# Performance work log

Measured on AMD Instinct MI355X. Metric: run time of the kernel, lower is better.

The kernel has to match this reference:

```python
"""Interleaved hybrid streaming-encoder trunk, DEPTH = 4 layers.

Layer i uses token mixer (i mod 3): 0 = Conformer convolution module,
1 = forgetting attention (FoX), 2 = S5 diagonal complex state-space layer.
Each layer: h <- h + W_out( mixer(W_in RMSNorm(h)) * SiLU(gate) ), where the
single input projection of the layer also emits the SiLU gate path (Mamba-style
widened branch) and there is no separate channel mixer.

Input  x: (BATCH, SEQ, D_MODEL) float32
Output  : (BATCH, SEQ, D_MODEL)
"""
import math
import jax, jax.numpy as jnp
from jax import lax

D_MODEL = 1024
BATCH = 8
SEQ = 2048
DEPTH = 4

N_MIXERS = 3
Q_BLOCK = 128
RMS_EPS = 1e-6
LN_EPS = 1e-5
CONV_WIDTH = D_MODEL
CONV_K = 31
FOX_HEAD_DIM = 64
FOX_HEADS = D_MODEL // FOX_HEAD_DIM
FOX_WIDTH = FOX_HEADS * FOX_HEAD_DIM
SSM_WIDTH = D_MODEL
SSM_GROUP = 16
SSM_GROUPS = SSM_WIDTH // SSM_GROUP
SSM_STATE = 64
DT_MIN = 1e-3
DT_MAX = 1e-1

N_CONV_LAYERS = len(range(0, DEPTH, N_MIXERS))
N_FOX_LAYERS = len(range(1, DEPTH, N_MIXERS))
N_SSM_LAYERS = len(range(2, DEPTH, N_MIXERS))


def rms_norm(x, g):
    xf = x.astype(jnp.float32)
    y = xf * lax.rsqrt(jnp.mean(xf * xf, axis=-1, keepdims=True) + RMS_EPS)
    return (y * g.astype(jnp.float32)).astype(x.dtype)


def head_rms(x, g):
    xf = x.astype(jnp.float32)
    return xf * lax.rsqrt(jnp.mean(xf * xf, axis=-1, keepdims=True) + RMS_EPS) * g.astype(jnp.float32)


def conv_mixer(h, w_in, conv_w, conv_b, ln_g, ln_b, w_out):
    z = h @ w_in
    a, b, gate = jnp.split(z, 3, axis=-1)
    u = a * jax.nn.sigmoid(b)
    u = lax.conv_general_dilated(
        u, conv_w[:, None, :], window_strides=(1,), padding=[(CONV_K - 1, 0)],
        dimension_numbers=("NWC", "WIO", "NWC"), feature_group_count=CONV_WIDTH,
    ) + conv_b
    uf = u.astype(jnp.float32)
    mu = jnp.mean(uf, axis=-1, keepdims=True)
    var = jnp.mean(jnp.square(uf - mu), axis=-1, keepdims=True)
    uf = (uf - mu) * lax.rsqrt(var + LN_EPS) * ln_g.astype(jnp.float32) + ln_b.astype(jnp.float32)
    u = jax.nn.silu(uf).astype(h.dtype) * jax.nn.silu(gate)
    return u @ w_out


def fox_mixer(h, w_in, f_bias, q_g, k_g, w_out):
    bsz, seq, _ = h.shape
    z = h @ w_in
    q, k, v, gate, f_logit = jnp.split(
        z, [FOX_WIDTH, 2 * FOX_WIDTH, 3 * FOX_WIDTH, 4 * FOX_WIDTH], axis=-1)
    shp = (bsz, seq, FOX_HEADS, FOX_HEAD_DIM)
    q = head_rms(q.reshape(shp), q_g)
    k = head_rms(k.reshape(shp), k_g)
    v = v.reshape(shp).astype(jnp.float32)
    log_f = jax.nn.log_sigmoid(f_logit.astype(jnp.float32) + f_bias.astype(jnp.float32))
    cum = jnp.cumsum(log_f, axis=1).transpose(0, 2, 1)
    scale = 1.0 / math.sqrt(FOX_HEAD_DIM)
    outs = []
    for blk in range(seq // Q_BLOCK):
        q0 = blk * Q_BLOCK
        q1 = q0 + Q_BLOCK
        s = jnp.einsum("bqhd,bkhd->bhqk", q[:, q0:q1], k[:, :q1]) * scale
        decay = cum[:, :, q0:q1, None] - cum[:, :, None, :q1]
        causal = jnp.arange(q0, q1)[:, None] >= jnp.arange(q1)[None, :]
        s = jnp.where(causal, s + decay, -jnp.inf)
        p = jax.nn.softmax(s, axis=-1)
        outs.append(jnp.einsum("bhqk,bkhd->bqhd", p, v[:, :q1]))
    o = jnp.concatenate(outs, axis=1).reshape(bsz, seq, FOX_WIDTH).astype(h.dtype)
    o = o * jax.nn.silu(gate)
    return o @ w_out


def _complex_affine_combine(e1, e2):
    a1r, a1i, b1r, b1i = e1
    a2r, a2i, b2r, b2i = e2
    ar = a2r * a1r - a2i * a1i
    ai = a2r * a1i + a2i * a1r
    br = a2r * b1r - a2i * b1i + b2r
    bi = a2r * b1i + a2i * b1r + b2i
    return (ar, ai, br, bi)


def ssm_mixer(h, w_in, log_dt, a_re, a_im, b_re, b_im, c_re, c_im, d_skip, w_glu, b_glu, w_out):
    bsz, seq, _ = h.shape
    f32 = jnp.float32
    z = h @ w_in
    u, gate = jnp.split(z, 2, axis=-1)
    uf = u.astype(f32)
    a_re = a_re.astype(f32)
    a_im = a_im.astype(f32)
    dt = jnp.exp(log_dt.astype(f32))[:, None]
    mag = jnp.exp(a_re * dt)
    ang = a_im * dt
    abar_re = mag * jnp.cos(ang)
    abar_im = mag * jnp.sin(ang)
    den = a_re * a_re + a_im * a_im
    nr = abar_re - 1.0
    ni = abar_im
    zr = ((nr * a_re + ni * a_im) / den)[..., None]
    zi = ((ni * a_re - nr * a_im) / den)[..., None]
    b_re = b_re.astype(f32)
    b_im = b_im.astype(f32)
    bb_re = zr * b_re - zi * b_im
    bb_im = zr * b_im + zi * b_re
    ug = uf.reshape(bsz, seq, SSM_GROUPS, SSM_GROUP)
    bu_re = jnp.einsum("bsgc,gpc->sbgp", ug, bb_re)
    bu_im = jnp.einsum("bsgc,gpc->sbgp", ug, bb_im)
    ar_t = jnp.broadcast_to(abar_re, (seq, 1, SSM_GROUPS, SSM_STATE))
    ai_t = jnp.broadcast_to(abar_im, (seq, 1, SSM_GROUPS, SSM_STATE))
    _, _, xr, xi = lax.associative_scan(
        _complex_affine_combine, (ar_t, ai_t, bu_re, bu_im), axis=0)
    y = (jnp.einsum("sbgp,gcp->bsgc", xr, c_re.astype(f32))
         - jnp.einsum("sbgp,gcp->bsgc", xi, c_im.astype(f32)))
    y = y.reshape(bsz, seq, SSM_WIDTH) + d_skip.astype(f32) * uf
    g = jax.nn.gelu(y)
    y = g * jax.nn.sigmoid(g @ w_glu.astype(f32) + b_glu.astype(f32))
    y = y.astype(h.dtype) * jax.nn.silu(gate)
    return y @ w_out


def setup_inputs(seed: int = 0) -> dict:
    key = jax.random.key(seed)
    ks = jax.random.split(key, 32)
    nrm = jax.random.normal
    D = D_MODEL
    x = nrm(ks[0], (BATCH, SEQ, D), jnp.float32)
    norm_g = 1.0 + 0.02 * nrm(ks[1], (DEPTH, D), jnp.float32)
    a_w_in = nrm(ks[2], (N_CONV_LAYERS, D, 3 * CONV_WIDTH), jnp.float32) * D ** -0.5
    a_conv_w = nrm(ks[3], (N_CONV_LAYERS, CONV_K, CONV_WIDTH), jnp.float32) * CONV_K ** -0.5
    a_conv_b = 0.02 * nrm(ks[4], (N_CONV_LAYERS, CONV_WIDTH), jnp.float32)
    a_ln_g = 1.0 + 0.02 * nrm(ks[5], (N_CONV_LAYERS, CONV_WIDTH), jnp.float32)
    a_ln_b = 0.02 * nrm(ks[6], (N_CONV_LAYERS, CONV_WIDTH), jnp.float32)
    a_w_out = nrm(ks[7], (N_CONV_LAYERS, CONV_WIDTH, D), jnp.float32) * CONV_WIDTH ** -0.5
    b_w_in = nrm(ks[8], (N_FOX_LAYERS, D, 4 * FOX_WIDTH + FOX_HEADS), jnp.float32) * D ** -0.5
    b_f_bias = jax.random.uniform(ks[9], (N_FOX_LAYERS, FOX_HEADS), jnp.float32, 1.0, 5.0)
    b_q_norm = 1.0 + 0.02 * nrm(ks[10], (N_FOX_LAYERS, FOX_HEAD_DIM), jnp.float32)
    b_k_norm = 1.0 + 0.02 * nrm(ks[11], (N_FOX_LAYERS, FOX_HEAD_DIM), jnp.float32)
    b_w_out = nrm(ks[12], (N_FOX_LAYERS, FOX_WIDTH, D), jnp.float32) * FOX_WIDTH ** -0.5
    G, P, Cg = SSM_GROUPS, SSM_STATE, SSM_GROUP
    c_w_in = nrm(ks[13], (N_SSM_LAYERS, D, 2 * SSM_WIDTH), jnp.float32) * D ** -0.5
    c_log_dt = jax.random.uniform(ks[14], (N_SSM_LAYERS, G), jnp.float32,
                                  math.log(DT_MIN), math.log(DT_MAX))
    c_a_re = -0.5 + 0.01 * nrm(ks[15], (N_SSM_LAYERS, G, P), jnp.float32)
    c_a_im = (jnp.pi * jnp.arange(P, dtype=jnp.float32))[None, None, :] \
        + 0.01 * nrm(ks[16], (N_SSM_LAYERS, G, P), jnp.float32)
    c_b_re = nrm(ks[17], (N_SSM_LAYERS, G, P, Cg), jnp.float32) * (2 * Cg) ** -0.5
    c_b_im = nrm(ks[18], (N_SSM_LAYERS, G, P, Cg), jnp.float32) * (2 * Cg) ** -0.5
    c_c_re = nrm(ks[19], (N_SSM_LAYERS, G, Cg, P), jnp.float32) * 0.5
    c_c_im = nrm(ks[20], (N_SSM_LAYERS, G, Cg, P), jnp.float32) * 0.5
    c_d = nrm(ks[21], (N_SSM_LAYERS, SSM_WIDTH), jnp.float32)
    c_w_glu = nrm(ks[22], (N_SSM_LAYERS, SSM_WIDTH, SSM_WIDTH), jnp.float32) * SSM_WIDTH ** -0.5
    c_b_glu = 0.02 * nrm(ks[23], (N_SSM_LAYERS, SSM_WIDTH), jnp.float32)
    c_w_out = nrm(ks[24], (N_SSM_LAYERS, SSM_WIDTH, D), jnp.float32) * SSM_WIDTH ** -0.5
    return {
        "x": x, "norm_g": norm_g,
        "a_w_in": a_w_in, "a_conv_w": a_conv_w, "a_conv_b": a_conv_b,
        "a_ln_g": a_ln_g, "a_ln_b": a_ln_b, "a_w_out": a_w_out,
        "b_w_in": b_w_in, "b_f_bias": b_f_bias, "b_q_norm": b_q_norm,
        "b_k_norm": b_k_norm, "b_w_out": b_w_out,
        "c_w_in": c_w_in, "c_log_dt": c_log_dt, "c_a_re": c_a_re, "c_a_im": c_a_im,
        "c_b_re": c_b_re, "c_b_im": c_b_im, "c_c_re": c_c_re, "c_c_im": c_c_im,
        "c_d": c_d, "c_w_glu": c_w_glu, "c_b_glu": c_b_glu, "c_w_out": c_w_out,
    }


def reference(x, norm_g,
              a_w_in, a_conv_w, a_conv_b, a_ln_g, a_ln_b, a_w_out,
              b_w_in, b_f_bias, b_q_norm, b_k_norm, b_w_out,
              c_w_in, c_log_dt, c_a_re, c_a_im, c_b_re, c_b_im, c_c_re, c_c_im,
              c_d, c_w_glu, c_b_glu, c_w_out):
    h = x
    for layer in range(DEPTH):
        kind = layer % N_MIXERS
        j = layer // N_MIXERS
        hn = rms_norm(h, norm_g[layer])
        if kind == 0:
            y = conv_mixer(hn, a_w_in[j], a_conv_w[j], a_conv_b[j], a_ln_g[j], a_ln_b[j], a_w_out[j])
        elif kind == 1:
            y = fox_mixer(hn, b_w_in[j], b_f_bias[j], b_q_norm[j], b_k_norm[j], b_w_out[j])
        else:
            y = ssm_mixer(hn, c_w_in[j], c_log_dt[j], c_a_re[j], c_a_im[j], c_b_re[j], c_b_im[j],
                          c_c_re[j], c_c_im[j], c_d[j], c_w_glu[j], c_b_glu[j], c_w_out[j])
        h = h + y
    return h
```

## Files before the change

kernel.hip:

```cpp
#include <hip/hip_runtime.h>
#include <hip/hip_cooperative_groups.h>
#include <cstdio>
#include <cstdint>
#include <cmath>
namespace cg = cooperative_groups;

constexpr int BATCH = 8, SEQ = 2048, DMODEL = 1024, MTOK = BATCH * SEQ;
constexpr int CONV_K = 31, NHEADS = 16, HDIM = 64, NGRP = 64, NST = 64, CGRP = 16;
constexpr float RMS_EPS = 1e-6f, LN_EPS = 1e-5f, LOG2E = 1.4426950408889634f;

namespace pg8 {
#define PG8_LAS __attribute__((address_space(3)))
typedef unsigned short bf16_t;
typedef short bf16x8 __attribute__((ext_vector_type(8)));
typedef float f32x4 __attribute__((ext_vector_type(4)));
typedef unsigned u32x4 __attribute__((ext_vector_type(4)));
constexpr int BM = 256, BK = 64, HALF = 128, HTB = HALF * BK * 2  , STAGE_BYTES = 8 * HTB, NXCD = 8, WGM = 8;

__host__ __device__ __forceinline__ int lds_byte(int r, int c) { const int st = (r >> 4) * 2 + (c >> 5), rr = r & 15, cc = c & 31, ob = rr * 64 + cc * 2; return st * 1024 + (ob ^ (((ob >> 9) & 1) << 5)); }
__host__ __device__ __forceinline__ void stage_rc(int b, int& R, int& C) { const int st = b / 1024, sb = b % 1024, swz = sb ^ (((sb >> 9) & 1) << 5); R = (st >> 1) * 16 + swz / 64; C = (st & 1) * 32 + (swz % 64) / 2; }
__host__ __device__ __forceinline__ int perm32(int rho) { const int n = rho >> 4, i = rho & 15; return 8 * (i >> 2) + 4 * n + (i & 3); }

struct Unit { int pm, pn; };
struct Gemm { const bf16_t* A; const bf16_t* Bt; int M, N, K; };

struct StaticOrder {
    int nM, nN, nwg, G, c;
    __host__ __device__ void init(int M, int N, int G_, int c_) { nM = M / BM; nN = N / BM; nwg = nM * nN; G = G_; c = c_; }
    __host__ __device__ bool next(int i, Unit& u) const {
        const long L = (long)i * G + c; if (L >= nwg) return false;
        int wgid = (int)L; { const int q = nwg / NXCD, r = nwg % NXCD, xcd = wgid % NXCD, off = wgid / NXCD; wgid = (xcd < r ? xcd * (q + 1) : r * (q + 1) + (xcd - r) * q) + off; }
        const int nig = WGM * nN, gid = wgid / nig, fm = gid * WGM, gsz = (nM - fm) < WGM ? (nM - fm) : WGM;
        u.pm = fm + ((wgid % nig) % gsz); u.pn = (wgid % nig) / gsz; return true;
    }
    __device__ __forceinline__ void a_ready(const Unit&) const {}
    __device__ __forceinline__ void done(const Unit&) const {}
};
__device__ __forceinline__ unsigned cvt_pk_bf16(float lo, float hi) { unsigned r; asm volatile("v_cvt_pk_bf16_f32 %0, %1, %2" : "=v"(r) : "v"(lo), "v"(hi)); return r; }
typedef float f32x2 __attribute__((ext_vector_type(2)));
typedef unsigned u32x2 __attribute__((ext_vector_type(2)));
__device__ __forceinline__ float sigm(float x) { return __builtin_amdgcn_rcpf(1.0f + __builtin_amdgcn_exp2f(-1.4426950408889634f * x)); }
__device__ __forceinline__ float silu(float x) { return x * sigm(x); }
__device__ __forceinline__ float bflo(unsigned w) { return __uint_as_float(w << 16); }
__device__ __forceinline__ float bfhi(unsigned w) { return __uint_as_float(w & 0xffff0000u); }
__device__ __forceinline__ void row_scales(float (&sc)[2][4], const float* P, int row0, int fq) {
#pragma unroll
    for (int ai = 0; ai < 2; ++ai)
#pragma unroll
        for (int m = 0; m < 4; ++m) { const f32x4 p = *(const f32x4*)(P + (size_t)(row0 + ai * HALF + m * 16) * 16 + 4 * fq);
            float s = (p[0] + p[1]) + (p[2] + p[3]); s += __shfl_xor(s, 16); s += __shfl_xor(s, 32);
            sc[ai][m] = rsqrtf(s * (1.0f / 1024.0f) + 1e-6f); }
}
struct EpiConvIn {
    static constexpr bool PERM = true, AFTER_DRAIN = false;
    const float* P; bf16_t* U; bf16_t* SG;
    __device__ __forceinline__ void operator()(const f32x4 (&acc)[2][2][4][2], const Unit& u, int wr, int wc, int fr, int fq) const {
        const int row0 = u.pm * BM + wr * 64 + fr; float sc[2][4]; row_scales(sc, P, row0, fq);
        if (u.pn < 8) {
            bf16_t* base = U + u.pn * 128 + wc * 32 + 8 * fq;
#pragma unroll
            for (int ai = 0; ai < 2; ++ai)
#pragma unroll
                for (int m = 0; m < 4; ++m) { const float s = sc[ai][m];
                    const f32x4 a0 = acc[ai][0][m][0] * s, a1 = acc[ai][0][m][1] * s, b0 = acc[ai][1][m][0] * s, b1 = acc[ai][1][m][1] * s; u32x4 w;
                    w.x = cvt_pk_bf16(a0[0] * sigm(b0[0]), a0[1] * sigm(b0[1])); w.y = cvt_pk_bf16(a0[2] * sigm(b0[2]), a0[3] * sigm(b0[3]));
                    w.z = cvt_pk_bf16(a1[0] * sigm(b1[0]), a1[1] * sigm(b1[1])); w.w = cvt_pk_bf16(a1[2] * sigm(b1[2]), a1[3] * sigm(b1[3]));
                    *(u32x4*)(base + (size_t)(row0 + ai * HALF + m * 16) * 1024) = w; }
        } else {
            bf16_t* base = SG + (u.pn - 8) * 256 + wc * 32 + 8 * fq;
#pragma unroll
            for (int ai = 0; ai < 2; ++ai)
#pragma unroll
                for (int m = 0; m < 4; ++m) { const float s = sc[ai][m];
#pragma unroll
                    for (int bj = 0; bj < 2; ++bj) { const f32x4 v0 = acc[ai][bj][m][0] * s, v1 = acc[ai][bj][m][1] * s; u32x4 w;
                        w.x = cvt_pk_bf16(silu(v0[0]), silu(v0[1])); w.y = cvt_pk_bf16(silu(v0[2]), silu(v0[3])); w.z = cvt_pk_bf16(silu(v1[0]), silu(v1[1])); w.w = cvt_pk_bf16(silu(v1[2]), silu(v1[3]));
                        *(u32x4*)(base + (size_t)(row0 + ai * HALF + m * 16) * 1024 + bj * HALF) = w; } }
        }
    }
};
struct EpiFoxIn {
    static constexpr bool PERM = true, AFTER_DRAIN = false;
    const float* P; bf16_t* Q; bf16_t* K; bf16_t* V; bf16_t* SG; const float* qg; const float* kg;
    __device__ __forceinline__ void operator()(const f32x4 (&acc)[2][2][4][2], const Unit& u, int wr, int wc, int fr, int fq) const {
        const int row0 = u.pm * BM + wr * 64 + fr; float sc[2][4]; row_scales(sc, P, row0, fq);
        const int sec = u.pn >> 2, colb = (4 * (u.pn & 3) + wc) * 64 + 8 * fq;
        if (sec < 2) {
            const float* g = sec == 0 ? qg : kg; bf16_t* dst = (sec == 0 ? Q : K) + colb; const float post = sec == 0 ? 0.125f * 1.4426950408889634f : 1.0f;
            f32x4 gv[2][2];
#pragma unroll
            for (int bj = 0; bj < 2; ++bj)
#pragma unroll
                for (int n = 0; n < 2; ++n) gv[bj][n] = *(const f32x4*)(g + 32 * bj + 8 * fq + 4 * n);
#pragma unroll
            for (int ai = 0; ai < 2; ++ai)
#pragma unroll
                for (int m = 0; m < 4; ++m) { const float s = sc[ai][m]; f32x4 x[2][2]; float ss = 0.f;
#pragma unroll
                    for (int bj = 0; bj < 2; ++bj)
#pragma unroll
                        for (int n = 0; n < 2; ++n) { x[bj][n] = acc[ai][bj][m][n] * s; ss += (x[bj][n][0] * x[bj][n][0] + x[bj][n][1] * x[bj][n][1]) + (x[bj][n][2] * x[bj][n][2] + x[bj][n][3] * x[bj][n][3]); }
                    ss += __shfl_xor(ss, 16); ss += __shfl_xor(ss, 32);
                    const float r = rsqrtf(ss * (1.0f / 64.0f) + 1e-6f) * post;
#pragma unroll
                    for (int bj = 0; bj < 2; ++bj) { const f32x4 y0 = x[bj][0] * gv[bj][0] * r, y1 = x[bj][1] * gv[bj][1] * r; u32x4 w;
                        w.x = cvt_pk_bf16(y0[0], y0[1]); w.y = cvt_pk_bf16(y0[2], y0[3]); w.z = cvt_pk_bf16(y1[0], y1[1]); w.w = cvt_pk_bf16(y1[2], y1[3]);
                        *(u32x4*)(dst + (size_t)(row0 + ai * HALF + m * 16) * 1024 + 32 * bj) = w; } }
        } else {
            bf16_t* dst = (sec == 2 ? V : SG) + colb;
#pragma unroll
            for (int ai = 0; ai < 2; ++ai)
#pragma unroll
                for (int m = 0; m < 4; ++m) { const float s = sc[ai][m];
#pragma unroll
                    for (int bj = 0; bj < 2; ++bj) { f32x4 v0 = acc[ai][bj][m][0] * s, v1 = acc[ai][bj][m][1] * s;
                        if (sec == 3) { v0 = (f32x4){silu(v0[0]), silu(v0[1]), silu(v0[2]), silu(v0[3])}; v1 = (f32x4){silu(v1[0]), silu(v1[1]), silu(v1[2]), silu(v1[3])}; }
                        u32x4 w; w.x = cvt_pk_bf16(v0[0], v0[1]); w.y = cvt_pk_bf16(v0[2], v0[3]); w.z = cvt_pk_bf16(v1[0], v1[1]); w.w = cvt_pk_bf16(v1[2], v1[3]);
                        *(u32x4*)(dst + (size_t)(row0 + ai * HALF + m * 16) * 1024 + 32 * bj) = w; } }
        }
    }
};
struct EpiSsmIn {
    static constexpr bool PERM = true, AFTER_DRAIN = false;
    const float* P; bf16_t* U; bf16_t* SG;
    __device__ __forceinline__ void operator()(const f32x4 (&acc)[2][2][4][2], const Unit& u, int wr, int wc, int fr, int fq) const {
        const int row0 = u.pm * BM + wr * 64 + fr; float sc[2][4]; row_scales(sc, P, row0, fq);
        const bool gate = u.pn >= 4; bf16_t* dst = (gate ? SG : U) + (u.pn & 3) * 256 + wc * 32 + 8 * fq;
#pragma unroll
        for (int ai = 0; ai < 2; ++ai)
#pragma unroll
            for (int m = 0; m < 4; ++m) { const float s = sc[ai][m];
#pragma unroll
                for (int bj = 0; bj < 2; ++bj) { f32x4 v0 = acc[ai][bj][m][0] * s, v1 = acc[ai][bj][m][1] * s;
                    if (gate) { v0 = (f32x4){silu(v0[0]), silu(v0[1]), silu(v0[2]), silu(v0[3])}; v1 = (f32x4){silu(v1[0]), silu(v1[1]), silu(v1[2]), silu(v1[3])}; }
                    u32x4 w; w.x = cvt_pk_bf16(v0[0], v0[1]); w.y = cvt_pk_bf16(v0[2], v0[3]); w.z = cvt_pk_bf16(v1[0], v1[1]); w.w = cvt_pk_bf16(v1[2], v1[3]);
                    *(u32x4*)(dst + (size_t)(row0 + ai * HALF + m * 16) * 1024 + bj * HALF) = w; } }
    }
};
struct EpiOut {
    static constexpr bool PERM = true, AFTER_DRAIN = false;
    bf16_t* hb; float* P; float* out; int last;
    __device__ __forceinline__ void operator()(const f32x4 (&acc)[2][2][4][2], const Unit& u, int wr, int wc, int fr, int fq) const {
        const int row0 = u.pm * BM + wr * 64 + fr, col0 = u.pn * BM + wc * 32 + 8 * fq;
#pragma unroll
        for (int ai = 0; ai < 2; ++ai)
#pragma unroll
            for (int m = 0; m < 4; ++m) { const int row = row0 + ai * HALF + m * 16; float ss = 0.f;
#pragma unroll
                for (int bj = 0; bj < 2; ++bj) { const size_t off = (size_t)row * 1024 + col0 + bj * HALF;
                    const u32x4 r = *(const u32x4*)(hb + off);
                    const f32x4 h0 = (f32x4){bflo(r.x), bfhi(r.x), bflo(r.y), bfhi(r.y)} + acc[ai][bj][m][0], h1 = (f32x4){bflo(r.z), bfhi(r.z), bflo(r.w), bfhi(r.w)} + acc[ai][bj][m][1];
                    if (last) { __builtin_nontemporal_store(h0, (f32x4*)(out + off)); __builtin_nontemporal_store(h1, (f32x4*)(out + off + 4)); }
                    else { ss += ((h0[0] * h0[0] + h0[1] * h0[1]) + (h0[2] * h0[2] + h0[3] * h0[3])) + ((h1[0] * h1[0] + h1[1] * h1[1]) + (h1[2] * h1[2] + h1[3] * h1[3]));
                        u32x4 w; w.x = cvt_pk_bf16(h0[0], h0[1]); w.y = cvt_pk_bf16(h0[2], h0[3]); w.z = cvt_pk_bf16(h1[0], h1[1]); w.w = cvt_pk_bf16(h1[2], h1[3]); *(u32x4*)(hb + off) = w; } }
                if (!last) { ss += __shfl_xor(ss, 16); ss += __shfl_xor(ss, 32); if (fq == 0) P[(size_t)row * 16 + 4 * u.pn + wc] = ss; } }
    }
};
struct EpiGlu {
    static constexpr bool PERM = true, AFTER_DRAIN = false;
    const bf16_t* G; const bf16_t* SG; const float* bias; bf16_t* Y;
    __device__ __forceinline__ void operator()(const f32x4 (&acc)[2][2][4][2], const Unit& u, int wr, int wc, int fr, int fq) const {
        const int row0 = u.pm * BM + wr * 64 + fr, col0 = u.pn * BM + wc * 32 + 8 * fq;
        f32x4 bv[2][2];
#pragma unroll
        for (int bj = 0; bj < 2; ++bj)
#pragma unroll
            for (int n = 0; n < 2; ++n) bv[bj][n] = *(const f32x4*)(bias + col0 + bj * HALF + 4 * n);
#pragma unroll
        for (int ai = 0; ai < 2; ++ai)
#pragma unroll
            for (int m = 0; m < 4; ++m)
#pragma unroll
                for (int bj = 0; bj < 2; ++bj) { const size_t off = (size_t)(row0 + ai * HALF + m * 16) * 1024 + col0 + bj * HALF;
                    const u32x4 gq = *(const u32x4*)(G + off), sq = *(const u32x4*)(SG + off);
                    const f32x4 t0 = acc[ai][bj][m][0] + bv[bj][0], t1 = acc[ai][bj][m][1] + bv[bj][1]; u32x4 w;
                    w.x = cvt_pk_bf16(bflo(gq.x) * sigm(t0[0]) * bflo(sq.x), bfhi(gq.x) * sigm(t0[1]) * bfhi(sq.x));
                    w.y = cvt_pk_bf16(bflo(gq.y) * sigm(t0[2]) * bflo(sq.y), bfhi(gq.y) * sigm(t0[3]) * bfhi(sq.y));
                    w.z = cvt_pk_bf16(bflo(gq.z) * sigm(t1[0]) * bflo(sq.z), bfhi(gq.z) * sigm(t1[1]) * bfhi(sq.z));
                    w.w = cvt_pk_bf16(bflo(gq.w) * sigm(t1[2]) * bflo(sq.w), bfhi(gq.w) * sigm(t1[3]) * bfhi(sq.w));
                    *(u32x4*)(Y + off) = w; }
    }
};

template <class Epi, class Sched, bool ALIGN_EPI = false, bool SP2 = false>
__device__ __forceinline__ void gemm_phase(PG8_LAS unsigned char* lds, const Gemm g, const Sched& S, const Epi& E, const int tid) {
    const int wid = __builtin_amdgcn_readfirstlane(tid >> 6), lane = tid & 63, wr = wid >> 2, wc = wid & 3, fr = lane & 15, fq = lane >> 4;
    const int K = g.K, nt = K / BK;
    unsigned voffA[2], voffB[2];
#pragma unroll
    for (int i = 0; i < 2; ++i) { int R, C; stage_rc(tid * 16 + i * 8192, R, C); const int Rb = Epi::PERM ? ((R & ~31) + perm32(R & 31)) : R;
        voffA[i] = (unsigned)(R * K + C) * 2u; voffB[i] = (unsigned)(Rb * K + C) * 2u; }
    const size_t kstep = (size_t)(BK * 2);
    const size_t hstep = (size_t)HALF * K * 2;
    const size_t tstep = 2 * hstep;
    const unsigned ldsw = (unsigned)wid * 1024u;
    const int aoff = lds_byte(wr * 64 + fr, fq * 8), boff = lds_byte(wc * 32 + fr, fq * 8);
#define PG8_SA(b, h) (((b) * 2 + (h)) * HTB)
#define PG8_SB(b, h) ((4 + (b) * 2 + (h)) * HTB)
#define PG8_STAGE(bufoff, gbase, voff) do { _Pragma("unroll") for (int _i = 0; _i < 2; ++_i) \
        __builtin_amdgcn_global_load_lds((const unsigned*)((const char*)(gbase) + (voff)[_i]), (PG8_LAS unsigned*)(lds + (bufoff) + ldsw + _i * 8192), 16, 0, 0); } while (0)
#define PG8_LDA(dst, b, h) do { _Pragma("unroll") for (int m = 0; m < 4; ++m) _Pragma("unroll") for (int k = 0; k < 2; ++k) dst[m][k] = *(const PG8_LAS bf16x8*)(lds + PG8_SA(b, h) + aoff + m * 2048 + k * 1024); } while (0)
#define PG8_LDB(dst, b, h) do { _Pragma("unroll") for (int n = 0; n < 2; ++n) _Pragma("unroll") for (int k = 0; k < 2; ++k) dst[n][k] = *(const PG8_LAS bf16x8*)(lds + PG8_SB(b, h) + boff + n * 2048 + k * 1024); } while (0)
#define PG8_MMA(ai, bj, At, Bt) do { __builtin_amdgcn_s_setprio(1); _Pragma("unroll") for (int m = 0; m < 4; ++m) _Pragma("unroll") for (int n = 0; n < 2; ++n) _Pragma("unroll") for (int k = 0; k < 2; ++k) \
        acc[ai][bj][m][n] = __builtin_amdgcn_mfma_f32_16x16x32_bf16(Bt[n][k], At[m][k], acc[ai][bj][m][n], 0, 0, 0); __builtin_amdgcn_s_setprio(0); } while (0)
#define PG8_WAIT_V(n) asm volatile("s_waitcnt vmcnt(" #n ")" ::: "memory")
#define PG8_WAIT_L(n) asm volatile("s_waitcnt lgkmcnt(" #n ")" ::: "memory")
#define PG8_BAR __builtin_amdgcn_s_barrier()
#define PG8_SCHED __builtin_amdgcn_sched_barrier(0)
    Unit cur, nxt; int ui = 0;
    if (!S.next(0, cur)) return;
    f32x4 acc[2][2][4][2];
#pragma unroll
    for (int a = 0; a < 2; ++a)
#pragma unroll
        for (int b = 0; b < 2; ++b)
#pragma unroll
            for (int m = 0; m < 4; ++m)
#pragma unroll
                for (int n = 0; n < 2; ++n) acc[a][b][m][n] = (f32x4){0.f, 0.f, 0.f, 0.f};
    bf16x8 At[4][2], B0[2][2], B1[2][2];
    const char* cA = (const char*)g.A + (size_t)cur.pm * tstep; const char* cB = (const char*)g.Bt + (size_t)cur.pn * tstep;
    S.a_ready(cur);
    if constexpr (SP2) {
        PG8_STAGE(PG8_SB(0, 0), cB, voffB); PG8_STAGE(PG8_SB(0, 1), cB + hstep, voffB); PG8_STAGE(PG8_SA(0, 0), cA, voffA); PG8_STAGE(PG8_SA(0, 1), cA + hstep, voffA);
        if (wr == 1) PG8_BAR;
        PG8_WAIT_V(2); PG8_BAR;
        PG8_STAGE(PG8_SB(1, 0), cB + kstep, voffB); PG8_STAGE(PG8_SA(1, 0), cA + kstep, voffA); PG8_STAGE(PG8_SB(1, 1), cB + hstep + kstep, voffB);
        PG8_WAIT_V(6); PG8_BAR;
    } else {
        PG8_STAGE(PG8_SB(0, 0), cB, voffB); PG8_STAGE(PG8_SA(0, 0), cA, voffA); PG8_STAGE(PG8_SB(0, 1), cB + hstep, voffB); PG8_STAGE(PG8_SA(0, 1), cA + hstep, voffA);
        if (wr == 1) PG8_BAR;
        PG8_WAIT_V(4); PG8_BAR;
        PG8_STAGE(PG8_SB(1, 0), cB + kstep, voffB); PG8_STAGE(PG8_SA(1, 0), cA + kstep, voffA); PG8_STAGE(PG8_SB(1, 1), cB + hstep + kstep, voffB);
        PG8_WAIT_V(6); PG8_BAR;
    }
    for (;;) {
        const bool has_next = S.next(ui + 1, nxt);
        const char* nA = has_next ? (const char*)g.A + (size_t)nxt.pm * tstep : cA; const char* nB = has_next ? (const char*)g.Bt + (size_t)nxt.pn * tstep : cB;
        for (int t = 0; t < nt; t += 2) {
            const bool last = (t == nt - 2);
            const char* a1 = cA + (size_t)(t + 1) * kstep;
            const char* a2 = last ? nA : cA + (size_t)(t + 2) * kstep; const char* b2 = last ? nB : cB + (size_t)(t + 2) * kstep;
            const char* a3 = a2 + kstep; const char* b3 = b2 + kstep;
            if (last && has_next) S.a_ready(nxt);
            if constexpr (SP2) {
            PG8_LDB(B0, 0, 0); PG8_LDB(B1, 0, 1); PG8_SCHED; PG8_LDA(At, 0, 0); PG8_STAGE(PG8_SA(1, 1), a1 + hstep, voffA);
            PG8_WAIT_V(8); PG8_WAIT_L(0); PG8_BAR; PG8_MMA(0, 0, At, B0); PG8_MMA(0, 1, At, B1); PG8_BAR; PG8_SCHED;
            PG8_LDA(At, 0, 1); PG8_STAGE(PG8_SB(0, 0), b2, voffB); PG8_STAGE(PG8_SB(0, 1), b2 + hstep, voffB); PG8_STAGE(PG8_SA(0, 0), a2, voffA);
            PG8_WAIT_V(8); PG8_WAIT_L(0); PG8_BAR; PG8_MMA(1, 0, At, B0); PG8_MMA(1, 1, At, B1); PG8_BAR; PG8_SCHED;
            PG8_LDB(B0, 1, 0); PG8_LDB(B1, 1, 1); PG8_SCHED; PG8_LDA(At, 1, 0); PG8_STAGE(PG8_SA(0, 1), a2 + hstep, voffA);
            PG8_WAIT_V(8); PG8_WAIT_L(0); PG8_BAR; PG8_MMA(0, 0, At, B0); PG8_MMA(0, 1, At, B1); PG8_BAR; PG8_SCHED;
            PG8_LDA(At, 1, 1); PG8_STAGE(PG8_SB(1, 0), b3, voffB); PG8_STAGE(PG8_SB(1, 1), b3 + hstep, voffB); PG8_STAGE(PG8_SA(1, 0), a3, voffA);
            PG8_WAIT_V(8); PG8_WAIT_L(0); PG8_BAR; PG8_MMA(1, 0, At, B0); PG8_MMA(1, 1, At, B1); PG8_BAR; PG8_SCHED;
            } else {
            PG8_LDB(B0, 0, 0); PG8_SCHED; PG8_LDA(At, 0, 0); PG8_STAGE(PG8_SA(1, 1), a1 + hstep, voffA);
            PG8_WAIT_L(8); PG8_BAR; PG8_WAIT_L(0); PG8_MMA(0, 0, At, B0); PG8_BAR; PG8_SCHED;
            PG8_LDB(B1, 0, 1); PG8_STAGE(PG8_SB(0, 0), b2, voffB);
            PG8_BAR; PG8_WAIT_L(0); PG8_MMA(0, 1, At, B1); PG8_BAR;
            PG8_LDA(At, 0, 1); PG8_STAGE(PG8_SA(0, 0), a2, voffA);
            PG8_BAR; PG8_WAIT_L(0); PG8_MMA(1, 0, At, B0); PG8_BAR; PG8_SCHED;
            PG8_STAGE(PG8_SB(0, 1), b2 + hstep, voffB);
            PG8_WAIT_V(6); PG8_BAR; PG8_MMA(1, 1, At, B1); PG8_BAR;
            PG8_LDB(B0, 1, 0); PG8_SCHED; PG8_LDA(At, 1, 0); PG8_STAGE(PG8_SA(0, 1), a2 + hstep, voffA);
            PG8_WAIT_L(8); PG8_BAR; PG8_WAIT_L(0); PG8_MMA(0, 0, At, B0); PG8_BAR; PG8_SCHED;
            PG8_LDB(B1, 1, 1); PG8_STAGE(PG8_SB(1, 0), b3, voffB);
            PG8_BAR; PG8_WAIT_L(0); PG8_MMA(0, 1, At, B1); PG8_BAR;
            PG8_LDA(At, 1, 1); PG8_STAGE(PG8_SA(1, 0), a3, voffA);
            PG8_BAR; PG8_WAIT_L(0); PG8_MMA(1, 0, At, B0); PG8_BAR; PG8_SCHED;
            PG8_STAGE(PG8_SB(1, 1), b3 + hstep, voffB);
            PG8_WAIT_V(6); PG8_BAR; PG8_MMA(1, 1, At, B1); PG8_BAR;
            }
        }
        if constexpr (ALIGN_EPI) { if (wr == 0) PG8_BAR; }
        if constexpr (!Epi::AFTER_DRAIN) { E(acc, cur, wr, wc, fr, fq); S.done(cur); }
        if (!has_next) break;
#pragma unroll
        for (int a = 0; a < 2; ++a)
#pragma unroll
            for (int b = 0; b < 2; ++b)
#pragma unroll
                for (int m = 0; m < 4; ++m)
#pragma unroll
                    for (int n = 0; n < 2; ++n) acc[a][b][m][n] = (f32x4){0.f, 0.f, 0.f, 0.f};
        cur = nxt; cA = nA; cB = nB; ++ui;
        if constexpr (ALIGN_EPI) { if (wr == 1) PG8_BAR; }
    }
    PG8_WAIT_V(0);
    if constexpr (!ALIGN_EPI) { if (wr == 0) PG8_BAR; }
    PG8_BAR;
    if constexpr (Epi::AFTER_DRAIN) { E.fused(acc, cur, wr, wc, fr, fq, lds, wid, lane); S.done(cur); }
#undef PG8_SA
#undef PG8_SB
#undef PG8_STAGE
#undef PG8_LDA
#undef PG8_LDB
#undef PG8_MMA
#undef PG8_WAIT_V
#undef PG8_WAIT_L
#undef PG8_BAR
#undef PG8_SCHED
}
}
#include <hip/hip_bf16.h>
#include <cmath>
namespace attn_body {
using bf16=__hip_bfloat16;
using bf16x8=__attribute__((ext_vector_type(8)))short;
using s16x4=__attribute__((ext_vector_type(4)))short;
using f32x16=__attribute__((ext_vector_type(16)))float;
using u32x4=__attribute__((ext_vector_type(4)))unsigned;
constexpr int BATCH=8,NHEAD=16,SEQ=2048,D=64,DM=NHEAD*D;
constexpr int NW=8,QBLK=32,QB=QBLK*NW,KVBLK=64,NQB=SEQ/QB;
constexpr int ATTN_PITCH=DM, ATTN_UNIT_ROWS=QB;
__device__ __forceinline__ int crow(int r,int hi){return (r&3)+8*(r>>2)+4*hi;}
#define SBAR() __builtin_amdgcn_sched_barrier(0)
__device__ __forceinline__ void cmask(f32x16&p0,f32x16&p1,int jb,int qrel,int hi){
  const float NEG=-INFINITY; int kb=64*jb+4*hi;
  #pragma unroll
  for(int r=0;r<16;++r){int kv=kb+(r&3)+8*(r>>2); if(kv>qrel)p0[r]=NEG; if(kv+32>qrel)p1[r]=NEG;}
}

constexpr int NSLOT=3, SLOTB=8192;
constexpr int LDS_K=0, LDS_V=NSLOT*SLOTB, LDS_WS=2*NSLOT*SLOTB, LDS_OST=LDS_WS+NW*64*4, LDS_CK=LDS_OST+NW*4096, LDS_BYTES=LDS_CK+SEQ*8;
constexpr float C2=0.125f*1.4426950408889634f;
__device__ __forceinline__ void glds16(const void*gsrc,unsigned lds_dst){unsigned keep;
  asm volatile("s_mov_b32 %0, m0\n\ts_mov_b32 m0, %2\n\ts_nop 0\n\tglobal_load_lds_dwordx4 %1, off\n\ts_mov_b32 m0, %0":"=&s"(keep):"v"(gsrc),"s"(lds_dst):"memory");}
__device__ __forceinline__ float max3f(float a,float b,float c){float r;asm("v_max3_f32 %0, %1, %2, %3":"=v"(r):"v"(a),"v"(b),"v"(c));return r;}
__device__ __forceinline__ float max2f(float a,float b){float r;asm("v_max_f32_e32 %0, %1, %2":"=v"(r):"v"(a),"v"(b));return r;}
__device__ __forceinline__ float fadd_s(float a,float b){float r;asm("v_add_f32_e32 %0, %1, %2":"=v"(r):"v"(a),"v"(b));return r;}
__device__ __forceinline__ float fsub_s(float a,float b){float r;asm("v_sub_f32_e32 %0, %1, %2":"=v"(r):"v"(a),"v"(b));return r;}
typedef float f32x2_t __attribute__((ext_vector_type(2))); typedef __bf16 bf16x2_t __attribute__((ext_vector_type(2)));
__device__ __forceinline__ unsigned cvtpk_s(float lo,float hi){f32x2_t v={lo,hi};bf16x2_t b=__builtin_convertvector(v,bf16x2_t);return __builtin_bit_cast(unsigned,b);}
#define WAIT_BAR(N) asm volatile("s_waitcnt vmcnt(" #N ") lgkmcnt(0)\n\ts_barrier":::"memory")

__device__ __forceinline__ void qkt(f32x16&p0,f32x16&p1,const char*Kslot,const bf16x8*qr,int r32,int hi){
  const char*kb=Kslot+hi*1024+r32*16;
  #pragma unroll
  for(int d0=0;d0<4;++d0){
    const bf16x8 b0=*reinterpret_cast<const bf16x8*>(kb+d0*2048);
    const bf16x8 b1=*reinterpret_cast<const bf16x8*>(kb+d0*2048+512);
    p0=__builtin_amdgcn_mfma_f32_32x32x16_bf16(b0,qr[d0],p0,0,0,0);p1=__builtin_amdgcn_mfma_f32_32x32x16_bf16(b1,qr[d0],p1,0,0,0);}
}
typedef __attribute__((address_space(3))) const char* lds_cptr;
typedef short v4i16_t __attribute__((ext_vector_type(4)));
__device__ __forceinline__ void kload8(bf16x8*kf,lds_cptr kp){
  kf[0]=*(const __attribute__((address_space(3))) bf16x8*)(kp);      kf[1]=*(const __attribute__((address_space(3))) bf16x8*)(kp+512);
  kf[2]=*(const __attribute__((address_space(3))) bf16x8*)(kp+2048); kf[3]=*(const __attribute__((address_space(3))) bf16x8*)(kp+2560);
  kf[4]=*(const __attribute__((address_space(3))) bf16x8*)(kp+4096); kf[5]=*(const __attribute__((address_space(3))) bf16x8*)(kp+4608);
  kf[6]=*(const __attribute__((address_space(3))) bf16x8*)(kp+6144); kf[7]=*(const __attribute__((address_space(3))) bf16x8*)(kp+6656);
}
__device__ __forceinline__ void kload2(bf16x8*kf,lds_cptr kp,int j){ kf[2*j]=*(const __attribute__((address_space(3))) bf16x8*)(kp+j*2048); kf[2*j+1]=*(const __attribute__((address_space(3))) bf16x8*)(kp+j*2048+512); }
__device__ __forceinline__ s16x4 vtr(lds_cptr p){ return __builtin_bit_cast(s16x4,__builtin_amdgcn_ds_read_tr16_b64_v4i16((__attribute__((address_space(3))) v4i16_t*)p)); }
__device__ __forceinline__ float rowmax(const f32x16&p0,const f32x16&p1){
  float a=max3f(p0[0],p0[1],p1[0]),b=max3f(p0[2],p0[3],p1[1]);a=max3f(a,p1[2],p1[3]);
  #pragma unroll
  for(int r=4;r<16;r+=4){a=max3f(a,p0[r],p0[r+1]);b=max3f(b,p0[r+2],p0[r+3]);a=max3f(a,p1[r],p1[r+1]);b=max3f(b,p1[r+2],p1[r+3]);}
  const float m=max2f(a,b);
  auto rr=__builtin_amdgcn_permlane32_swap(__float_as_uint(m),__float_as_uint(m),false,false);
  return max2f(__uint_as_float(rr[0]),__uint_as_float(rr[1]));
}
__device__ __forceinline__ void pv(f32x16*o,int vb,bf16x8 pa0,bf16x8 pa1,bf16x8 pa2,bf16x8 pa3){
  #pragma unroll
  for(int d0=0;d0<2;++d0){s16x4 lo[4],hi[4];
    #pragma unroll
    for(int ks=0;ks<4;++ks){
      asm volatile("ds_read_b64_tr_b16 %0,%1 offset:%c2":"=&v"(lo[ks]):"v"(vb),"i"(d0*4096+ks*1024):"memory");
      asm volatile("ds_read_b64_tr_b16 %0,%1 offset:%c2":"=&v"(hi[ks]):"v"(vb),"i"(d0*4096+ks*1024+512):"memory");}
    asm volatile("s_waitcnt lgkmcnt(0)":::"memory");SBAR();
    #define PK(k) (bf16x8){lo[k][0],lo[k][1],lo[k][2],lo[k][3],hi[k][0],hi[k][1],hi[k][2],hi[k][3]}
    o[d0]=__builtin_amdgcn_mfma_f32_32x32x16_bf16(pa0,PK(0),o[d0],0,0,0);
    o[d0]=__builtin_amdgcn_mfma_f32_32x32x16_bf16(pa1,PK(1),o[d0],0,0,0);
    o[d0]=__builtin_amdgcn_mfma_f32_32x32x16_bf16(pa2,PK(2),o[d0],0,0,0);
    o[d0]=__builtin_amdgcn_mfma_f32_32x32x16_bf16(pa3,PK(3),o[d0],0,0,0);
    #undef PK
  }
}

typedef __attribute__((address_space(3))) const float* lds_fptr;
typedef float f32x4_t __attribute__((ext_vector_type(4)));
typedef unsigned u32x2_t __attribute__((ext_vector_type(2)));
__device__ __forceinline__ unsigned bfr(float f){ const unsigned u=__float_as_uint(f); return (u+0x7fffu+((u>>16)&1u))>>16; }
__device__ __forceinline__ void split3(float v,unsigned&h,unsigned&m,unsigned&l){ h=bfr(v); const float r=v-__uint_as_float(h<<16); m=bfr(r); const float r2=r-__uint_as_float(m<<16); l=bfr(r2); }
__device__ __forceinline__ bf16x8 kxfrag(lds_cptr p){ const u32x2_t w=*(const __attribute__((address_space(3))) u32x2_t*)p; const u32x4 f={w[0],w[1],0xBF80BF80u,0u}; return __builtin_bit_cast(bf16x8,f); }
__device__ __forceinline__ bf16x8 mkqx(float mh,int hi){ unsigned h,m,l; split3(mh,h,m,l); u32x4 f={0x3F803F80u,0x3F80u|(h<<16),m|(l<<16),0u}; if(hi)f=u32x4{0u,0u,0u,0u}; return __builtin_bit_cast(bf16x8,f); }
#ifndef ATTN_STORE16
#define ATTN_STORE16(p,v) (*(u32x4*)(p)=(v))
#endif
template<int THRL> __device__ __forceinline__ void attn_unit(int b,int h,int qb,const bf16*Q,const bf16*__restrict__ K,const bf16*__restrict__ V,const bf16*__restrict__ SG,bf16*O,char*shm,const int tid_in,const bool pre,const bool nxt,const float bref){
  int tid=tid_in; asm volatile("":"+v"(tid));
  const int lane=tid&63,r32=lane&31,hi=lane>>5; const int wid=__builtin_amdgcn_readfirstlane(tid>>6);
  const long rowbase=(long)b*SEQ; const int q0=qb*QB;
  const bf16*Qw=Q+(rowbase+q0+wid*QBLK)*DM+h*D;
  const bf16*Kh=K+rowbase*DM+h*D,*Vh=V+rowbase*DM+h*D;
  const unsigned lds0=(unsigned)(uintptr_t)shm;
  float*wsf=(float*)(shm+LDS_WS)+wid*64;
  const bf16*ksrc=Kh+(long)lane*DM+wid*8;
  const bf16*vsrc=Vh+(long)(16*(wid&3)+(lane>>2))*DM+(wid>>2)*32+(lane&3)*8;
  const unsigned kdst=lds0+LDS_K+wid*1024, vdst=lds0+LDS_V+wid*1024;
  #define DMA_K(t,slot) glds16(ksrc+(long)(t)*KVBLK*DM,(unsigned)__builtin_amdgcn_readfirstlane(kdst+(slot)))
  #define DMA_V(t,slot) glds16(vsrc+(long)(t)*KVBLK*DM,(unsigned)__builtin_amdgcn_readfirstlane(vdst+(slot)))
  const int vb0=(int)(lds0+LDS_V)+((lane>>4)&1)*32+(lane&3)*8+(4*hi+((lane&15)>>2))*64;
  const char*Kbase=shm+LDS_K; bf16x8 kf[8];
  const lds_cptr shm3=(lds_cptr)shm; const lds_cptr kxp=shm3+LDS_CK+r32*8; const lds_cptr kp0=shm3+LDS_K+hi*1024+r32*16; const lds_cptr vp0=shm3+LDS_V+((lane>>4)&1)*32+(lane&3)*8+(4*hi+((lane&15)>>2))*64;
  const int NT=(q0+QB)/KVBLK;
  if(!pre){DMA_K(0,0);DMA_V(0,0);DMA_K(1,SLOTB);}
  bf16x8 qr[4];
  #pragma unroll
  for(int d0=0;d0<4;++d0)qr[d0]=*reinterpret_cast<const bf16x8*>(&Qw[(long)r32*DM+d0*16+hi*8]);
  float l_reg=0.f;f32x16 o[2];o[0]=f32x16{};o[1]=f32x16{};
  const int qrel=wid*QBLK+r32;
  #define CMASK(P0,P1,t) do{int jb_=(t)-(NT-4); if(jb_>=0)cmask(P0,P1,jb_,qrel,hi);}while(0)
  f32x16 pA0,pA1,pB0,pB1;
  int sl_prev=0,sl_cur=0,sl_next=SLOTB;
  #define ROT() do{sl_prev=sl_cur;sl_cur=sl_next;sl_next=(sl_next==(NSLOT-1)*SLOTB)?0:sl_next+SLOTB;}while(0)
  if(!pre){DMA_K(2,2*SLOTB);}
  WAIT_BAR(3);
  float mref; { const u32x2_t w=*(const __attribute__((address_space(3))) u32x2_t*)(shm3+LDS_CK+(q0+wid*QBLK+r32)*8); mref=(__uint_as_float(w[0]<<16)+__uint_as_float(w[0]&0xffff0000u))+__uint_as_float(w[1]<<16)+bref; }
  const bf16x8 qx=mkqx(mref,hi); const f32x16 zero16=f32x16{};
  pA0=__builtin_amdgcn_mfma_f32_32x32x16_bf16(kxfrag(kxp),qx,zero16,0,0,0); pA1=__builtin_amdgcn_mfma_f32_32x32x16_bf16(kxfrag(kxp+256),qx,zero16,0,0,0);
  qkt(pA0,pA1,Kbase,qr,r32,hi);asm volatile("s_nop 15\n\ts_nop 7":"+v"(pA0),"+v"(pA1));CMASK(pA0,pA1,0);
  _Pragma("unroll") for(int r=0;r<16;++r){pA0[r]=__builtin_amdgcn_exp2f(pA0[r]);pA1[r]=__builtin_amdgcn_exp2f(pA1[r]);}
  WAIT_BAR(0);
  DMA_K(3,0);DMA_V(1,SLOTB);
  ROT();
  kload8(kf,kp0+sl_cur);
  WAIT_BAR(2);
  s16x4 vlo[8],vhi[8]; u32x4 pw0,pw1,pw2,pw3;
  #define PKW(P,B) cvtpk_s(P[B],P[B+1])
  #define PAF(k) __builtin_bit_cast(bf16x8,pw##k)
  #define VFR(i) (bf16x8){vlo[i][0],vlo[i][1],vlo[i][2],vlo[i][3],vhi[i][0],vhi[i][1],vhi[i][2],vhi[i][3]}
  #define PIN(x) asm volatile("":"+v"(x))
  #define MX3(a,b,c) __builtin_fmaxf(__builtin_fmaxf((a),(b)),(c))
  #define GAPA(MF,A0,A1,A2,A3,W0,W1,PW) do{ MF; sacc+=A0; sacc+=A1; sacc+=A2; sacc+=A3; PIN(sacc); W0; W1; PIN(PW); SBAR(); }while(0)
  #define EX(v) __builtin_amdgcn_exp2f(v)
  #define GAPB(MF,X,B) do{ MF; X[B]=EX(X[B]); X[B+1]=EX(X[B+1]); X[B+2]=EX(X[B+2]); X[B+3]=EX(X[B+3]); PIN(X); SBAR(); }while(0)
  #define VRD(i) do{ vlo[i]=vtr(vp_+(((i)>>2)*4096+((i)&3)*1024)); vhi[i]=vtr(vp_+(((i)>>2)*4096+((i)&3)*1024+512)); }while(0)
  #define KRD(G,j) do{ if(G){ kload2(kf,kp0+sl_next,j); SBAR(); } }while(0)
  #define STEP(C0,C1,P0,P1,t,GK,GV,GL) do{ SBAR(); \
    const lds_cptr vp_=vp0+sl_prev; \
    C0=__builtin_amdgcn_mfma_f32_32x32x16_bf16(kxfrag(kxp+(t)*512),qx,zero16,0,0,0); C1=__builtin_amdgcn_mfma_f32_32x32x16_bf16(kxfrag(kxp+(t)*512+256),qx,zero16,0,0,0); SBAR(); \
    VRD(0); SBAR(); float sacc=(P0[0]+P0[1]); \
    GAPA(C0=__builtin_amdgcn_mfma_f32_32x32x16_bf16(kf[0],qr[0],C0,0,0,0), P0[2],P0[3],P0[4],P0[5],     pw0[0]=PKW(P0,0), pw0[1]=PKW(P0,2), pw0); \
    VRD(4); SBAR(); GAPA(C1=__builtin_amdgcn_mfma_f32_32x32x16_bf16(kf[1],qr[0],C1,0,0,0), P0[6],P0[7],P0[8],P0[9],     pw0[2]=PKW(P0,4), pw0[3]=PKW(P0,6), pw0); \
    VRD(1); SBAR(); GAPA(C0=__builtin_amdgcn_mfma_f32_32x32x16_bf16(kf[2],qr[1],C0,0,0,0),   P0[10],P0[11],P0[12],P0[13], pw1[0]=PKW(P0,8), pw1[1]=PKW(P0,10), pw1); \
    VRD(5); SBAR(); GAPA(C1=__builtin_amdgcn_mfma_f32_32x32x16_bf16(kf[3],qr[1],C1,0,0,0),   P0[14],P0[15],P1[0],P1[1],   pw1[2]=PKW(P0,12),pw1[3]=PKW(P0,14), pw1); \
    VRD(2); SBAR(); GAPA(C0=__builtin_amdgcn_mfma_f32_32x32x16_bf16(kf[4],qr[2],C0,0,0,0),   P1[2],P1[3],P1[4],P1[5],     pw2[0]=PKW(P1,0), pw2[1]=PKW(P1,2), pw2); \
    VRD(6); SBAR(); GAPA(C1=__builtin_amdgcn_mfma_f32_32x32x16_bf16(kf[5],qr[2],C1,0,0,0),   P1[6],P1[7],P1[8],P1[9],     pw2[2]=PKW(P1,4), pw2[3]=PKW(P1,6), pw2); \
    VRD(3); SBAR(); GAPA(C0=__builtin_amdgcn_mfma_f32_32x32x16_bf16(kf[6],qr[3],C0,0,0,0),   P1[10],P1[11],P1[12],P1[13], pw3[0]=PKW(P1,8), pw3[1]=PKW(P1,10), pw3); \
    VRD(7); SBAR(); GAPA(C1=__builtin_amdgcn_mfma_f32_32x32x16_bf16(kf[7],qr[3],C1,0,0,0),   P1[14],P1[15],0.f,0.f,       pw3[2]=PKW(P1,12),pw3[3]=PKW(P1,14), pw3); \
    l_reg+=sacc; \
    if(GK){DMA_K((t)+3,sl_cur);} if(GV){DMA_V((t)+1,sl_next);} \
    CMASK(C0,C1,t); \
    SBAR(); \
    GAPB(o[0]=__builtin_amdgcn_mfma_f32_32x32x16_bf16(PAF(0),VFR(0),o[0],0,0,0), C0,0); \
    GAPB(o[1]=__builtin_amdgcn_mfma_f32_32x32x16_bf16(PAF(0),VFR(4),o[1],0,0,0), C0,4); \
    KRD(GL,0); GAPB(o[0]=__builtin_amdgcn_mfma_f32_32x32x16_bf16(PAF(1),VFR(1),o[0],0,0,0), C0,8); \
    KRD(GL,1); GAPB(o[1]=__builtin_amdgcn_mfma_f32_32x32x16_bf16(PAF(1),VFR(5),o[1],0,0,0), C0,12); \
    KRD(GL,2); GAPB(o[0]=__builtin_amdgcn_mfma_f32_32x32x16_bf16(PAF(2),VFR(2),o[0],0,0,0), C1,0); \
    KRD(GL,3); GAPB(o[1]=__builtin_amdgcn_mfma_f32_32x32x16_bf16(PAF(2),VFR(6),o[1],0,0,0), C1,4); \
    GAPB(o[0]=__builtin_amdgcn_mfma_f32_32x32x16_bf16(PAF(3),VFR(3),o[0],0,0,0), C1,8); \
    GAPB(o[1]=__builtin_amdgcn_mfma_f32_32x32x16_bf16(PAF(3),VFR(7),o[1],0,0,0), C1,12); \
    }while(0)
  int t=1;
  #undef CMASK
  #define CMASK(P0,P1,t) do{}while(0)
  for(;t+5<NT;t+=2){
    STEP(pB0,pB1,pA0,pA1,t,true,true,true);     WAIT_BAR(2); ROT();
    STEP(pA0,pA1,pB0,pB1,t+1,true,true,true);   WAIT_BAR(2); ROT();
  }
  #undef CMASK
  #define CMASK(P0,P1,t) do{int jb_=(t)-(NT-4); if(jb_>=0)cmask(P0,P1,jb_,qrel,hi);}while(0)
  #define ENDW(tt) do{ if((tt)+3<NT){WAIT_BAR(2);} else if((tt)+2<NT){WAIT_BAR(1);} else {WAIT_BAR(0);} }while(0)
  for(;t+1<NT;t+=2){
    STEP(pB0,pB1,pA0,pA1,t,(t+3<NT),(t+1<NT),(t+1<NT));       ENDW(t);   ROT();
    STEP(pA0,pA1,pB0,pB1,t+1,(t+4<NT),(t+2<NT),(t+2<NT));     ENDW(t+1); ROT();
  }
  STEP(pB0,pB1,pA0,pA1,NT-1,false,false,false);
  u32x4 sgv[4]; { const bf16*SGw=SG+(rowbase+q0+wid*QBLK)*DM+h*D;
    #pragma unroll
    for(int i=0;i<4;++i) sgv[i]=*(const u32x4*)(SGw+(long)(i*8+(lane>>3))*DM+(lane&7)*8); }
  SBAR();
  { float sacc=pB0[0]+pB0[1]; _Pragma("unroll") for(int r=2;r<16;++r)sacc+=pB0[r]; _Pragma("unroll") for(int r=0;r<16;++r)sacc+=pB1[r]; l_reg+=sacc;
    pw0=(u32x4){PKW(pB0,0),PKW(pB0,2),PKW(pB0,4),PKW(pB0,6)};pw1=(u32x4){PKW(pB0,8),PKW(pB0,10),PKW(pB0,12),PKW(pB0,14)};pw2=(u32x4){PKW(pB1,0),PKW(pB1,2),PKW(pB1,4),PKW(pB1,6)};pw3=(u32x4){PKW(pB1,8),PKW(pB1,10),PKW(pB1,12),PKW(pB1,14)};
    SBAR(); pv(o,vb0+sl_cur,PAF(0),PAF(1),PAF(2),PAF(3)); }
  asm volatile("s_waitcnt lgkmcnt(0)\n\ts_barrier":::"memory");
  if(nxt){DMA_K(0,0);DMA_V(0,0);DMA_K(1,SLOTB);DMA_K(2,2*SLOTB);}
  #undef PKW
  #undef PAF
  #undef VFR
  #undef PIN
  #undef MX3
  #undef GAPA
  #undef GAPB
  #undef EX
  #undef VRD
  #undef KRD
  #undef STEP
  #undef ENDW
  {auto rr=__builtin_amdgcn_permlane32_swap(__float_as_uint(l_reg),__float_as_uint(l_reg),false,false);l_reg=__uint_as_float(rr[0])+__uint_as_float(rr[1]);}
  if(hi==0)wsf[32+r32]=l_reg;asm volatile("s_waitcnt lgkmcnt(0)":::"memory");
  float rli[16];
  #pragma unroll
  for(int r=0;r<16;++r)rli[r]=__builtin_amdgcn_rcpf(wsf[32+crow(r,hi)]);
  bf16*Ow=O+(rowbase+q0+wid*QBLK)*DM+h*D;
  { bf16*stg=(bf16*)(shm+LDS_OST)+wid*2048;
    #pragma unroll
    for(int r=0;r<16;++r){const int orow=crow(r,hi);
      #pragma unroll
      for(int d0=0;d0<2;++d0)stg[orow*64+d0*32+r32]=__float2bfloat16(o[d0][r]*rli[r]);}
    asm volatile("s_waitcnt lgkmcnt(0)":::"memory");
    #pragma unroll
    for(int i=0;i<4;++i){const int row=i*8+(lane>>3),ch=lane&7; u32x4 v=*(const u32x4*)(stg+row*64+ch*8); const u32x4 g=sgv[i];
      #pragma unroll
      for(int e=0;e<4;++e){ const float lo=__uint_as_float(v[e]<<16)*__uint_as_float(g[e]<<16), hh=__uint_as_float(v[e]&0xffff0000u)*__uint_as_float(g[e]&0xffff0000u); v[e]=cvtpk_s(lo,hh); }
      ATTN_STORE16(Ow+(long)row*DM+ch*8,v);} }
  asm volatile("s_waitcnt lgkmcnt(0)":::"memory");
  #undef DMA_K
  #undef DMA_V
  #undef CMASK
  #undef ROT
}
constexpr int ATTN_LDS_BYTES=LDS_BYTES;
struct AttnTensors { const bf16* Q; const bf16* K; const bf16* V; const bf16* SG; bf16* O; const float* cumloc; const float* ctot; const float* qg; const float* kg; };
struct AttnUnit { int bh; int qb; };
struct StaticOrder {
  int vcu, G;
  __device__ __forceinline__ explicit StaticOrder(int grid,int block):vcu((grid%8==0)?(block%8)*(grid/8)+block/8:block),G(grid){}
  __device__ __forceinline__ bool next(int i,AttnUnit&u)const{
    if(G==256){ if(i>=4)return false; const int s=vcu&1; u.bh=vcu>>1; u.qb=(i==0)?s:(i==1)?7-s:(i==2)?3-s:4+s; return true; }
    const int id=vcu+i*G; if(id>=BATCH*NHEAD*NQB)return false; u.bh=id/NQB; u.qb=id%NQB; return true; }
  __device__ __forceinline__ void a_ready(const AttnUnit&)const{}
  __device__ __forceinline__ void done(const AttnUnit&)const{}
};
template<class Sched,int THRL=8> __device__ __forceinline__ void attn_phase(char*lds,const AttnTensors&T,const Sched&S,const int tid){
  AttnUnit u,un; int cur_bh=-1; bool pre=false; bool has=S.next(0,u);
  float bref; { float gq=fabsf(T.qg[tid&63]),gk=fabsf(T.kg[tid&63]);
    #pragma unroll
    for(int o=1;o<64;o<<=1){ gq=fmaxf(gq,__shfl_xor(gq,o)); gk=fmaxf(gk,__shfl_xor(gk,o)); }
    bref=8.0f*1.4426950408889634f*gq*gk+1.0f; }
  for(int i=0;has;++i){ S.a_ready(u); const bool hasn=S.next(i+1,un); const bool nxt=hasn&&un.bh==u.bh;
    if(u.bh!=cur_bh){ cur_bh=u.bh;
      int tq=tid; asm volatile("":"+v"(tq));
      const int b_=u.bh/NHEAD,h_=u.bh%NHEAD,l_=tq&31,c_=tq>>4;
      float v=T.ctot[(size_t)(b_*(SEQ/64)+l_)*16+h_];
      #pragma unroll
      for(int o=1;o<32;o<<=1){ const float nn=__shfl_up(v,o,32); if(l_>=o)v+=nn; }
      const float pre=__shfl(v,(c_+31)&31,32); const float base=(c_==0)?0.f:pre;
      const f32x4_t cl=*(const f32x4_t*)(T.cumloc+((size_t)u.bh)*SEQ+4*tq);
      { u32x4 w0,w1; unsigned h_,m_,l_;
        split3(-(cl[0]+base),h_,m_,l_); w0[0]=h_|(m_<<16); w0[1]=l_|0xBF800000u; split3(-(cl[1]+base),h_,m_,l_); w0[2]=h_|(m_<<16); w0[3]=l_|0xBF800000u;
        split3(-(cl[2]+base),h_,m_,l_); w1[0]=h_|(m_<<16); w1[1]=l_|0xBF800000u; split3(-(cl[3]+base),h_,m_,l_); w1[2]=h_|(m_<<16); w1[3]=l_|0xBF800000u;
        *(u32x4*)(lds+LDS_CK+32*tq)=w0; *(u32x4*)(lds+LDS_CK+32*tq+16)=w1; }
      asm volatile("s_waitcnt vmcnt(0) lgkmcnt(0)\n\ts_barrier":::"memory"); }
    attn_unit<THRL>(u.bh/NHEAD,u.bh%NHEAD,u.qb,T.Q,T.K,T.V,T.SG,T.O,lds,tid,pre,nxt,bref); S.done(u); pre=nxt; u=un; has=hasn; }
}
#undef SBAR
#undef WAIT_BAR
}
#define LAS __attribute__((address_space(3)))
typedef unsigned short bf16_t;
typedef short bf16x8_t __attribute__((ext_vector_type(8)));
typedef float f32x4 __attribute__((ext_vector_type(4)));
typedef float f32x2 __attribute__((ext_vector_type(2)));
typedef unsigned u32x4 __attribute__((ext_vector_type(4)));
constexpr int NWAVES = 8;
constexpr int RING_BYTES = 131072, LDS_BYTES = 147456, MISC_OFF = LDS_BYTES - 256;
static_assert(attn_body::LDS_BYTES <= RING_BYTES, "attention scratch must fit the ring region");
constexpr size_t MiB = 1u << 20;
constexpr size_t WS_P = 1 * MiB, WS_CUMLOC = 2 * MiB, WS_CTOT = 3 * MiB, WS_SSM = 4 * MiB, WS_W = 16 * MiB, WS_HB = 52 * MiB;
constexpr size_t WS_B1 = 84 * MiB, WS_B2 = 116 * MiB, WS_B3 = 148 * MiB, WS_B4 = 180 * MiB, WS_Y = 212 * MiB, WS_END = 244 * MiB;
constexpr int W_C0IN = 0, W_C0OUT = 3072, W_FIN = 4096, W_FF = 8192, W_FOUT = 8448, W_SIN = 9472, W_SGLU = 11520, W_SOUT = 12544, W_C1IN = 13568, W_C1OUT = 16640, W_ROWS = 17664;
static_assert(WS_W + (size_t)W_ROWS * 2048 <= WS_HB, "weights fit");

__device__ __forceinline__ unsigned f2bf_(float f) { unsigned u = __builtin_bit_cast(unsigned, f); return (u + 0x7fffu + ((u >> 16) & 1u)) >> 16; }
__device__ __forceinline__ unsigned pk2(float lo, float hi) { return f2bf_(lo) | (f2bf_(hi) << 16); }
__device__ __forceinline__ float wave_sum(float v) {
#pragma unroll
    for (int o = 1; o < 64; o <<= 1) v += __shfl_xor(v, o);
    return v;
}
#define GAS __attribute__((address_space(1)))
#define RLX_AGENT __ATOMIC_RELAXED, __HIP_MEMORY_SCOPE_AGENT
#define LDS_WAIT() asm volatile("s_waitcnt lgkmcnt(0)" ::: "memory")
#define VM_WAIT() asm volatile("s_waitcnt vmcnt(0)" ::: "memory")
#define XB_TMO      128
#define XB_XCNT(j)  (256  + 64 * (j))
#define XB_XSUB(j)  (1280 + 64 * (j))
#define XB_XGEN(j)  (2304 + 64 * (j))
#define XB_TOP      3328
#define XB_TOPGEN   3392
#define XCD_BAR_WORDS 3456
#define XB_SPIN_CAP (1u << 18)

__device__ __forceinline__ unsigned xb_ld(unsigned* p)              { return __hip_atomic_load(p, __ATOMIC_RELAXED, __HIP_MEMORY_SCOPE_AGENT); }
__device__ __forceinline__ unsigned xb_add(unsigned* p, unsigned v) { return __hip_atomic_fetch_add(p, v, __ATOMIC_RELAXED, __HIP_MEMORY_SCOPE_AGENT); }
__device__ __forceinline__ unsigned xb_xcc_id() { return (unsigned)__builtin_amdgcn_s_getreg((3 << 11) | 20) & 0xFu; }
#define XB_SPIN(cond, bar) do { unsigned _sp = 0; while (cond) { __builtin_amdgcn_s_sleep(1); \
    if ((++_sp & 255u) == 0u) { if (xb_ld(&(bar)[XB_TMO])) break; if (_sp > XB_SPIN_CAP) { atomicAdd(&(bar)[XB_TMO], 1u); break; } } } } while (0)

struct XcdBarrier {
    unsigned* bar; unsigned x;
    volatile LAS unsigned* st;
};

__device__ __forceinline__ XcdBarrier xcd_barrier_post(unsigned* bar, volatile LAS unsigned* st, const int tid) {
    XcdBarrier b; b.bar = bar; b.x = xb_xcc_id(); b.st = st;
    if (tid == 0) (void)xb_add(&bar[XB_XCNT(b.x)], 1u);
    return b;
}
__device__ __forceinline__ void xcd_barrier_complete(unsigned* bar, unsigned x, unsigned& nloc, unsigned& nx) {
    const unsigned G = gridDim.x * gridDim.y * gridDim.z;
    unsigned sum, cnt, mine, sp = 0u;
    for (;;) {
        sum = 0u; cnt = 0u; mine = 0u;
#pragma unroll
        for (unsigned j = 0; j < 16; ++j) { const unsigned c = xb_ld(&bar[XB_XCNT(j)]); sum += c; cnt += (c > 0u) ? 1u : 0u; mine = (j == x) ? c : mine; }
        if (sum == G) break;
        __builtin_amdgcn_s_sleep(1);
        if ((++sp & 255u) == 0u) { if (xb_ld(&bar[XB_TMO])) break; if (sp > XB_SPIN_CAP) { atomicAdd(&bar[XB_TMO], 1u); break; } }
    }
    nloc = mine > 0u ? mine : 1u; nx = cnt > 0u ? cnt : 1u;
}

__device__ __forceinline__ void xcd_barrier(const XcdBarrier& b, const int tid) {
    asm volatile("s_waitcnt vmcnt(0)" ::: "memory");
    __syncthreads();
    if (tid == 0) {
        unsigned* bar = b.bar;
        __builtin_amdgcn_s_waitcnt(0);
        unsigned nloc = b.st[0], nx = b.st[1];
        if (nloc == 0u) { xcd_barrier_complete(bar, b.x, nloc, nx); b.st[0] = nloc; b.st[1] = nx; }
        const unsigned old = xb_add(&bar[XB_XSUB(b.x)], 1u);
        const unsigned gen = old / nloc;
        if (old + 1u == (gen + 1u) * nloc) {
            __builtin_amdgcn_fence(__ATOMIC_RELEASE, "agent");
            asm volatile("s_waitcnt vmcnt(0)" ::: "memory");
            const unsigned og = xb_add(&bar[XB_TOP], 1u);
            const unsigned tg = og / nx;
            if (og + 1u == (tg + 1u) * nx) xb_add(&bar[XB_TOPGEN], 1u);
            else XB_SPIN(xb_ld(&bar[XB_TOPGEN]) == tg, bar);
            __builtin_amdgcn_fence(__ATOMIC_ACQUIRE, "agent");
            xb_add(&bar[XB_XGEN(b.x)], 1u);
            asm volatile("s_waitcnt vmcnt(0)" ::: "memory");
        } else {
            XB_SPIN(xb_ld(&bar[XB_XGEN(b.x)]) == gen, bar);
            __builtin_amdgcn_fence(__ATOMIC_ACQUIRE, "agent");
            asm volatile("s_waitcnt vmcnt(0)" ::: "memory");
        }
    }
    __syncthreads();
}

__device__ __forceinline__ int lane_id_fresh() { int r; asm volatile("v_mbcnt_lo_u32_b32 %0, -1, 0\n\tv_mbcnt_hi_u32_b32 %0, -1, %0" : "=v"(r)); return r; }
struct Args { const float* in[25]; float* out; unsigned char* ws; int ph_lo, ph_hi; };

__device__ __forceinline__ int dst_row32(int s, int mode) {
    if (mode == 1) { if (s < 1024) return 256 * (s >> 7) + (s & 127); if (s < 2048) { const int t = s - 1024; return 256 * (t >> 7) + 128 + (t & 127); } return s; }
    if (mode == 2) { const int sec = s >> 10, hd = (s & 1023) >> 6, bj = (s & 63) >> 5, e = s & 31; return 1024 * sec + 256 * (hd >> 2) + 128 * bj + 32 * (hd & 3) + e; }
    return s;
}
__device__ __forceinline__ void p0_transpose_item(const float* W, int ldw, int N, const float* gain, bf16_t* WT, int mode, int item, int lane) {
    const int nblk = N / 64, kb = item / nblk, nb = item % nblk, k0 = 64 * kb, n0 = 64 * nb, q = lane >> 4, nn = lane & 15;
    f32x4 v[16]; f32x4 gk[4];
    const float* src = W + (size_t)(k0 + 16 * q) * ldw + n0 + 4 * nn;
#pragma unroll
    for (int i = 0; i < 16; ++i) v[i] = __builtin_nontemporal_load((const f32x4*)(src + (size_t)i * ldw));
#pragma unroll
    for (int i = 0; i < 4; ++i) gk[i] = (f32x4){1.f, 1.f, 1.f, 1.f};
    if (gain) {
#pragma unroll
        for (int i = 0; i < 4; ++i) gk[i] = *(const f32x4*)(gain + k0 + 16 * q + 4 * i);
    }
#pragma unroll
    for (int i = 0; i < 16; ++i) v[i] = v[i] * gk[i >> 2][i & 3];
#pragma unroll
    for (int e = 0; e < 4; ++e) { const int n = 4 * nn + e, r = dst_row32(n0 + (n & 32), mode) + (n & 31); bf16_t* d = WT + (size_t)r * 1024 + k0 + 16 * q;
#pragma unroll
        for (int h = 0; h < 2; ++h) { u32x4 o; o.x = pk2(v[8 * h][e], v[8 * h + 1][e]); o.y = pk2(v[8 * h + 2][e], v[8 * h + 3][e]); o.z = pk2(v[8 * h + 4][e], v[8 * h + 5][e]); o.w = pk2(v[8 * h + 6][e], v[8 * h + 7][e]);
            *(u32x4*)(d + 8 * h) = o; } }
}
__device__ __forceinline__ void p0_prologue(const Args& a, LAS unsigned char* lds, int vcu, int G, const int tid) {
    const int lane = tid & 63, wave = __builtin_amdgcn_readfirstlane(tid >> 6);
    const int gw = vcu * NWAVES + wave, NGW = G * NWAVES;
    bf16_t* WB = (bf16_t*)(a.ws + WS_W);
    const float* ng = a.in[1];
    constexpr int I3072 = 16 * 3072 / 64, I1024 = 16 * 1024 / 64, I4096 = 16 * 4096 / 64, I2048 = 16 * 2048 / 64;
    constexpr int NITEMS = 2 * I3072 + 5 * I1024 + I4096 + I2048;
    const int nfull = NITEMS / NGW, nloop = nfull + ((NITEMS - nfull * NGW) + G * NWAVES - 1) / (G * NWAVES);
    for (int k = 0; k < nloop; ++k) {
        const int it = k < nfull ? k * NGW + gw : nfull * NGW + (k - nfull) * NGW + vcu + G * wave;
        if (it >= NITEMS) continue;
        int r = it;
        if (r < I3072) { p0_transpose_item(a.in[2], 3072, 3072, ng, WB + (size_t)W_C0IN * 1024, 1, r, lane); continue; } r -= I3072;
        if (r < I1024) { p0_transpose_item(a.in[7], 1024, 1024, nullptr, WB + (size_t)W_C0OUT * 1024, 0, r, lane); continue; } r -= I1024;
        if (r < I4096) { p0_transpose_item(a.in[8], 4112, 4096, ng + 1024, WB + (size_t)W_FIN * 1024, 2, r, lane); continue; } r -= I4096;
        if (r < I1024) { p0_transpose_item(a.in[12], 1024, 1024, nullptr, WB + (size_t)W_FOUT * 1024, 0, r, lane); continue; } r -= I1024;
        if (r < I2048) { p0_transpose_item(a.in[13], 2048, 2048, ng + 2048, WB + (size_t)W_SIN * 1024, 0, r, lane); continue; } r -= I2048;
        if (r < I1024) { p0_transpose_item(a.in[22], 1024, 1024, nullptr, WB + (size_t)W_SGLU * 1024, 0, r, lane); continue; } r -= I1024;
        if (r < I1024) { p0_transpose_item(a.in[24], 1024, 1024, nullptr, WB + (size_t)W_SOUT * 1024, 0, r, lane); continue; } r -= I1024;
        if (r < I3072) { p0_transpose_item(a.in[2] + (size_t)1024 * 3072, 3072, 3072, ng + 3072, WB + (size_t)W_C1IN * 1024, 1, r, lane); continue; } r -= I3072;
        p0_transpose_item(a.in[7] + (size_t)1024 * 1024, 1024, 1024, nullptr, WB + (size_t)W_C1OUT * 1024, 0, r, lane);
    }
    for (int e = vcu * 512 + tid; e < 16 * 1024; e += G * 512) { const int n = e >> 10, k = e & 1023; WB[(size_t)(W_FF + n) * 1024 + k] = (bf16_t)f2bf_(a.in[8][(size_t)k * 4112 + 4096 + n] * ng[1024 + k]); }
    bf16_t* hb = (bf16_t*)(a.ws + WS_HB); float* P = (float*)(a.ws + WS_P);
    for (int m0 = 4 * gw; m0 < MTOK; m0 += 4 * NGW) {
        f32x4 v[4][4];
#pragma unroll
        for (int r = 0; r < 4; ++r)
#pragma unroll
            for (int j = 0; j < 4; ++j) v[r][j] = __builtin_nontemporal_load(((const f32x4*)(a.in[0] + (size_t)(m0 + r) * 1024)) + lane + 64 * j);
#pragma unroll
        for (int r = 0; r < 4; ++r) { float s = 0.f; unsigned long long* o8 = (unsigned long long*)(hb + (size_t)(m0 + r) * 1024) + lane;
#pragma unroll
            for (int j = 0; j < 4; ++j) { const f32x4 x = v[r][j]; s += (x[0] * x[0] + x[1] * x[1]) + (x[2] * x[2] + x[3] * x[3]);
                o8[64 * j] = (unsigned long long)pk2(x[0], x[1]) | ((unsigned long long)pk2(x[2], x[3]) << 32); }
            s = wave_sum(s);
            if (lane < 4) ((f32x4*)(P + (size_t)(m0 + r) * 16))[lane] = (f32x4){lane == 0 ? s : 0.f, 0.f, 0.f, 0.f}; }
    }
}
__device__ __forceinline__ void conv_phase(LAS unsigned char* lds, const bf16_t* U, const bf16_t* SG, const float* cw, const float* cb, const float* lg, const float* lb, bf16_t* Y, int vcu, int G, const int tid) {
    const int lane = tid & 63, wave = __builtin_amdgcn_readfirstlane(tid >> 6);
    f32x2 w[CONV_K];
#pragma unroll
    for (int j = 0; j < CONV_K; ++j) w[j] = *(const f32x2*)(cw + (size_t)j * 1024 + 2 * tid);
    const f32x2 bias = *(const f32x2*)(cb + 2 * tid);
    LAS float* tile = (LAS float*)lds;
    for (int unit = vcu; unit < MTOK / 32; unit += G) {
        const int t0 = unit * 32, seq0 = t0 & ~(SEQ - 1);

        f32x2 out[32];
#pragma unroll
        for (int tt = 0; tt < 32; ++tt) out[tt] = bias;
#pragma unroll
        for (int i = 0; i < 62; ++i) {
            const int row = t0 - 30 + i, rowc = row < seq0 ? seq0 : row;
            const unsigned raw = *(const unsigned*)(U + (size_t)rowc * 1024 + 2 * tid);
            f32x2 uv; uv.x = __uint_as_float(raw << 16); uv.y = __uint_as_float(raw & 0xffff0000u);
            if (row < seq0) uv = (f32x2){0.f, 0.f};
#pragma unroll
            for (int tt = (i > 30 ? i - 30 : 0); tt <= (i < 31 ? i : 31); ++tt) out[tt] += w[i - tt] * uv;
        }
#pragma unroll
        for (int tt = 0; tt < 32; ++tt) *(LAS f32x2*)(tile + tt * 1024 + 2 * tid) = out[tt];
        __syncthreads();
        {
            u32x4 sgv[4][2]; f32x4 gg[4], bbv[4];
#pragma unroll
            for (int q = 0; q < 4; ++q)
#pragma unroll
                for (int hf = 0; hf < 2; ++hf) sgv[q][hf] = __builtin_nontemporal_load((const u32x4*)(SG + (size_t)(t0 + wave * 4 + q) * 1024 + 8 * lane + 512 * hf));
#pragma unroll
            for (int hf = 0; hf < 2; ++hf) { gg[2 * hf] = *(const f32x4*)(lg + 8 * lane + 512 * hf); gg[2 * hf + 1] = *(const f32x4*)(lg + 8 * lane + 512 * hf + 4);
                bbv[2 * hf] = *(const f32x4*)(lb + 8 * lane + 512 * hf); bbv[2 * hf + 1] = *(const f32x4*)(lb + 8 * lane + 512 * hf + 4); }
            f32x4 v[4][4]; float s1[4], s2[4];
#pragma unroll
            for (int q = 0; q < 4; ++q) { const LAS float* tr = tile + (wave * 4 + q) * 1024 + 8 * lane;
                v[q][0] = *(const LAS f32x4*)(tr); v[q][1] = *(const LAS f32x4*)(tr + 4); v[q][2] = *(const LAS f32x4*)(tr + 512); v[q][3] = *(const LAS f32x4*)(tr + 516);
                s1[q] = 0.f; s2[q] = 0.f;
#pragma unroll
                for (int j = 0; j < 4; ++j) { s1[q] += (v[q][j][0] + v[q][j][1]) + (v[q][j][2] + v[q][j][3]); s2[q] += (v[q][j][0] * v[q][j][0] + v[q][j][1] * v[q][j][1]) + (v[q][j][2] * v[q][j][2] + v[q][j][3] * v[q][j][3]); } }
#pragma unroll
            for (int o = 1; o < 64; o <<= 1)
#pragma unroll
                for (int q = 0; q < 4; ++q) { s1[q] += __shfl_xor(s1[q], o); s2[q] += __shfl_xor(s2[q], o); }
#pragma unroll
            for (int q = 0; q < 4; ++q) {
                const float mu = s1[q] * (1.0f / 1024.0f), var = fmaxf(s2[q] * (1.0f / 1024.0f) - mu * mu, 0.f), rstd = rsqrtf(var + LN_EPS);
                const size_t off = (size_t)(t0 + wave * 4 + q) * 1024 + 8 * lane;
#pragma unroll
                for (int hf = 0; hf < 2; ++hf) { const u32x4 sg = sgv[q][hf];
                    const f32x4 y0 = (v[q][2 * hf] - mu) * rstd * gg[2 * hf] + bbv[2 * hf], y1 = (v[q][2 * hf + 1] - mu) * rstd * gg[2 * hf + 1] + bbv[2 * hf + 1]; u32x4 o;
                    o.x = pg8::cvt_pk_bf16(pg8::silu(y0[0]) * pg8::bflo(sg.x), pg8::silu(y0[1]) * pg8::bfhi(sg.x));
                    o.y = pg8::cvt_pk_bf16(pg8::silu(y0[2]) * pg8::bflo(sg.y), pg8::silu(y0[3]) * pg8::bfhi(sg.y));
                    o.z = pg8::cvt_pk_bf16(pg8::silu(y1[0]) * pg8::bflo(sg.z), pg8::silu(y1[1]) * pg8::bfhi(sg.z));
                    o.w = pg8::cvt_pk_bf16(pg8::silu(y1[2]) * pg8::bflo(sg.w), pg8::silu(y1[3]) * pg8::bfhi(sg.w));
                    *(u32x4*)(Y + off + 512 * hf) = o; }
            }
        }
        __syncthreads();
    }
}
__device__ __forceinline__ void fcum_phase(LAS unsigned char* lds, const bf16_t* hb, const bf16_t* Wf, const float* P, const float* fbias, float* cumloc, float* ctot, int vcu, int G, const int tid) {
    const int lane = tid & 63, wave = __builtin_amdgcn_readfirstlane(tid >> 6);
    LAS float* part = (LAS float*)lds;
    LAS float* lf = part + 2 * 64 * 17;
    for (int ch = vcu; ch < MTOK / 64; ch += G) {
        f32x4 pq[2][4];
#pragma unroll
        for (int e = 0; e < 2; ++e) { const f32x4* pp = (const f32x4*)(P + (size_t)(ch * 64 + ((tid + 512 * e) >> 4)) * 16); pq[e][0] = pp[0]; pq[e][1] = pp[1]; pq[e][2] = pp[2]; pq[e][3] = pp[3]; }
        {
            const int tg = wave & 3, kh = wave >> 2, tok0 = ch * 64 + tg * 16;
            const bf16_t* ap = hb + (size_t)(tok0 + (lane & 15)) * 1024 + kh * 512 + 8 * (lane >> 4);
            const bf16_t* bp = Wf + (size_t)(lane & 15) * 1024 + kh * 512 + 8 * (lane >> 4);
            bf16x8_t av[16], bv[16];
#pragma unroll
            for (int ks = 0; ks < 16; ++ks) { av[ks] = *(const bf16x8_t*)(ap + ks * 32); bv[ks] = *(const bf16x8_t*)(bp + ks * 32); }
            f32x4 acc = (f32x4){0.f, 0.f, 0.f, 0.f};
#pragma unroll
            for (int ks = 0; ks < 16; ++ks) acc = __builtin_amdgcn_mfma_f32_16x16x32_bf16(av[ks], bv[ks], acc, 0, 0, 0);
#pragma unroll
            for (int r = 0; r < 4; ++r) part[(kh * 64 + tg * 16 + 4 * (lane >> 4) + r) * 17 + (lane & 15)] = acc[r];
        }
        __syncthreads();
#pragma unroll
        for (int e = 0; e < 2; ++e) {
            const int idx = tid + 512 * e, tl = idx >> 4, h = idx & 15;
            const f32x4 p0 = pq[e][0], p1 = pq[e][1], p2 = pq[e][2], p3 = pq[e][3];
            const float ss = ((p0[0] + p0[1]) + (p0[2] + p0[3])) + ((p1[0] + p1[1]) + (p1[2] + p1[3])) + ((p2[0] + p2[1]) + (p2[2] + p2[3])) + ((p3[0] + p3[1]) + (p3[2] + p3[3]));
            const float x = (part[tl * 17 + h] + part[(64 + tl) * 17 + h]) * rsqrtf(ss * (1.0f / 1024.0f) + RMS_EPS) + fbias[h];
            lf[tl * 17 + h] = (fminf(x, 0.f) - log1pf(__expf(-fabsf(x)))) * LOG2E; }
        __syncthreads();
#pragma unroll
        for (int e = 0; e < 2; ++e) {
            const int h = 2 * wave + e; float c = lf[lane * 17 + h];
#pragma unroll
            for (int o = 1; o < 64; o <<= 1) { const float nn = __shfl_up(c, o); if (lane >= o) c += nn; }
            const int b = ch / (SEQ / 64), cc = ch % (SEQ / 64);
            cumloc[((size_t)(b * NHEADS + h)) * SEQ + cc * 64 + lane] = c;
            if (lane == 63) ctot[(size_t)ch * 16 + h] = c; }
        __syncthreads();
    }
}
constexpr int SSM_OFF_BM = 0, SSM_OFF_PW = 65536, SSM_OFF_KT = SSM_OFF_PW + 2560, SSM_OFF_CM = SSM_OFF_KT + 8704, SSM_GS = SSM_OFF_CM + 65536;
constexpr size_t WS_SSM_PN = 13 * MiB;
static_assert(WS_SSM + (size_t)NGRP * SSM_GS <= WS_SSM_PN && SSM_GS <= MISC_OFF, "ssm tables");

__device__ __forceinline__ f32x4 cmul2(const f32x4 a, const f32x4 x) { return (f32x4){a[0] * x[0] - a[1] * x[1], a[0] * x[1] + a[1] * x[0], a[2] * x[2] - a[3] * x[3], a[2] * x[3] + a[3] * x[2]}; }
template <int CTRL> __device__ __forceinline__ float dpp_f(float v) { return __builtin_bit_cast(float, __builtin_amdgcn_update_dpp(0, __builtin_bit_cast(int, v), CTRL, 0xf, 0xf, true)); }
template <int CTRL> __device__ __forceinline__ f32x4 dpp4(const f32x4 v) { return (f32x4){dpp_f<CTRL>(v[0]), dpp_f<CTRL>(v[1]), dpp_f<CTRL>(v[2]), dpp_f<CTRL>(v[3])}; }

__device__ __forceinline__ void ssm_tables(const Args& a, LAS unsigned char* lds, int vcu, int G, const int tid) {
    const float* log_dt = a.in[14]; const float* a_re = a.in[15]; const float* a_im = a.in[16]; const float* b_re = a.in[17]; const float* b_im = a.in[18];
    const float* c_re = a.in[19]; const float* c_im = a.in[20];
    LAS float* pw = (LAS float*)lds;
    LAS float* bb = pw + 17 * 64 * 2;
    LAS float* big = bb + 64 * 16 * 2;
    LAS float* cc = big + 21 * 64 * 2;
    for (int unit = vcu; unit < 4 * NGRP; unit += G) {
        const int g = unit >> 2, sub = unit & 3;
        __syncthreads();
        const double dt = exp((double)log_dt[g]);
        for (int job = tid; job < 38 * 64; job += 512) { const int li = job >> 6, p = job & 63;
            const int l = li < 17 ? li : (li < 22 ? (16 << (li - 17)) : 16 * (li - 22));
            const double are = a_re[g * 64 + p], aim = a_im[g * 64 + p];
            double ang = aim * dt * (double)l; ang -= 6.283185307179586 * rint(ang * 0.15915494309189535);
            const float mag = expf((float)(are * dt * (double)l)); float sn, cs; sincosf((float)ang, &sn, &cs);
            LAS float* d = li < 17 ? pw + (li * 64 + p) * 2 : big + ((li - 17) * 64 + p) * 2; d[0] = mag * cs; d[1] = mag * sn; }
        for (int job = tid; job < 1024; job += 512) { cc[job * 2] = c_re[(size_t)g * 1024 + job]; cc[job * 2 + 1] = c_im[(size_t)g * 1024 + job]; }
        for (int job = tid; job < 1024; job += 512) { const int p = job >> 4, c = job & 15;
            const float are = a_re[g * 64 + p], aim = a_im[g * 64 + p], x = are * (float)dt;
            double ang = (double)aim * dt; ang -= 6.283185307179586 * rint(ang * 0.15915494309189535);
            float sn, cs, sh, ch; sincosf((float)ang, &sn, &cs); sincosf(0.5f * (float)ang, &sh, &ch);
            const float em1 = expm1f(x), nr = em1 * cs - 2.0f * sh * sh, ni = (em1 + 1.0f) * sn, den = are * are + aim * aim;
            const float zr = (nr * are + ni * aim) / den, zi = (ni * are - nr * aim) / den;
            const float br = b_re[(size_t)(g * 64 + p) * 16 + c], bi = b_im[(size_t)(g * 64 + p) * 16 + c];
            bb[(p * 16 + c) * 2] = zr * br - zi * bi; bb[(p * 16 + c) * 2 + 1] = zr * bi + zi * br; }
        __syncthreads();
        unsigned char* gb = a.ws + WS_SSM + (size_t)g * SSM_GS;
        for (int job = tid; job < 1024; job += 512) {
            const int fl = job >> 6, l = job & 63, rt = 2 * sub + (fl >> 3), s = fl & 7, R = 16 * rt + (l & 15), p = R >> 1, part = R & 1, j = 2 * s + (l >> 5), c0 = 8 * ((l >> 4) & 1);
            const float pr = pw[((15 - j) * 64 + p) * 2], pi = pw[((15 - j) * 64 + p) * 2 + 1]; float v[8];
#pragma unroll
            for (int e = 0; e < 8; ++e) { const float xr = bb[(p * 16 + c0 + e) * 2], xi = bb[(p * 16 + c0 + e) * 2 + 1]; v[e] = part ? (pr * xi + pi * xr) : (pr * xr - pi * xi); }
            *(u32x4*)(gb + SSM_OFF_BM + ((rt * 8 + s) * 64 + l) * 16) = (u32x4){pk2(v[0], v[1]), pk2(v[2], v[3]), pk2(v[4], v[5]), pk2(v[6], v[7])}; }
        for (int job = tid; job < 1024; job += 512) {
            const int fl = job >> 6, l = job & 63, i = 4 * sub + (fl >> 2), s = fl & 3, c = l & 15, q = l >> 4; float v[8];
#pragma unroll
            for (int e = 0; e < 8; ++e) { const int R = 16 * (2 * s + (e >> 2)) + 4 * q + (e & 3), p = R >> 1, part = R & 1;
                const float cr = cc[(c * 64 + p) * 2], ci = cc[(c * 64 + p) * 2 + 1], pr = pw[((i + 1) * 64 + p) * 2], pi = pw[((i + 1) * 64 + p) * 2 + 1];
                v[e] = part ? -(cr * pi + ci * pr) : (cr * pr - ci * pi); }
            *(u32x4*)(gb + SSM_OFF_CM + ((i * 4 + s) * 64 + l) * 16) = (u32x4){pk2(v[0], v[1]), pk2(v[2], v[3]), pk2(v[4], v[5]), pk2(v[6], v[7])}; }
        for (int idx = sub + 4 * tid; idx < 17 * 256; idx += 2048) {
            const int lagi = idx >> 8, c = (idx >> 4) & 15, c2 = idx & 15; float acc = 0.f;
            if (lagi > 0)
#pragma unroll 16
            for (int p = 0; p < 64; ++p) { const float cr = cc[(c * 64 + p) * 2], ci = cc[(c * 64 + p) * 2 + 1], pr = pw[((lagi - 1) * 64 + p) * 2], pi = pw[((lagi - 1) * 64 + p) * 2 + 1];
                const float tr = cr * pr - ci * pi, ti = cr * pi + ci * pr; acc += tr * bb[(p * 16 + c2) * 2] - ti * bb[(p * 16 + c2) * 2 + 1]; }
            *(bf16_t*)(gb + SSM_OFF_KT + idx * 2) = (bf16_t)f2bf_(acc); }
        if (sub == 0) for (int job = tid; job < 21 * 32; job += 512) {
            const int d = job >> 5, rt = (job >> 2) & 7, q = job & 3, p0 = 8 * rt + 2 * q;
            const f32x4 v = (f32x4){big[(d * 64 + p0) * 2], big[(d * 64 + p0) * 2 + 1], big[(d * 64 + p0 + 1) * 2], big[(d * 64 + p0 + 1) * 2 + 1]};
            if (d < 5) *(f32x4*)(gb + SSM_OFF_PW + ((d * 8 + rt) * 4 + q) * 16) = v;
            else *(f32x4*)(a.ws + WS_SSM_PN + ((((size_t)g * 8 + rt) * 16 + (d - 5)) * 4 + q) * 16) = v; }
    }
}
constexpr int SSM_OFF_EX = SSM_GS;
static_assert(SSM_OFF_EX + 8 * 128 * 4 <= MISC_OFF, "ssm exchange area");
__device__ __forceinline__ void ssm_phase(LAS unsigned char* lds, unsigned char* ws, const bf16_t* U, const float* dsk, bf16_t* GO, int vcu, int G, const int tid) {
    const int lane = tid & 63, wave = __builtin_amdgcn_readfirstlane(tid >> 6), n = lane & 15, q = lane >> 4;
    for (int unit = vcu; unit < 4 * NGRP; unit += G) {
        const int g = unit >> 2, sub = unit & 3;
        __syncthreads();
        { const unsigned char* gb = ws + WS_SSM + (size_t)g * SSM_GS;
          constexpr int NFULL = SSM_GS / 8192, TAIL = SSM_GS - NFULL * 8192; u32x4 tv[NFULL + 1];
#pragma unroll
          for (int it = 0; it < NFULL; ++it) tv[it] = ((const u32x4*)(gb + it * 8192))[tid];
          tv[NFULL] = ((const u32x4*)(gb + NFULL * 8192))[tid < TAIL / 16 ? tid : 0];
#pragma unroll
          for (int it = 0; it < NFULL; ++it) ((LAS u32x4*)(lds + it * 8192))[tid] = tv[it];
          if (tid < TAIL / 16) ((LAS u32x4*)(lds + NFULL * 8192))[tid] = tv[NFULL]; }
        __syncthreads();
        const int pair = sub * 8 + wave, b = pair >> 2, seg = pair & 3;
        const LAS f32x4* PW = (const LAS f32x4*)(lds + SSM_OFF_PW);
        const f32x4* PN = (const f32x4*)(ws + WS_SSM_PN) + (size_t)g * 8 * 16 * 4;
#define A16(rt) (PW[(4 * 8 + (rt)) * 4 + QQ])
#define QQ q
        const int tokb = b * SEQ + seg * 512;
        const bf16_t* Ub = U + (size_t)tokb * 1024 + g * 16; bf16_t* Gb = GO + (size_t)tokb * 1024 + g * 16;
        unsigned uoff = (unsigned)((16 * n + (lane >> 5)) * 1024 + 8 * ((lane >> 4) & 1)), eoff = (unsigned)(16 * n * 1024 + 4 * q);
        f32x4 I0[8], I1[8];
        {
            bf16x8_t uf[8];
#pragma unroll
            for (int s = 0; s < 8; ++s) uf[s] = *(const bf16x8_t*)((Ub + (2 * s) * 1024) + uoff);
            bf16x8_t fa[2][8];
#pragma unroll
            for (int s = 0; s < 8; ++s) fa[0][s] = *(const LAS bf16x8_t*)(lds + SSM_OFF_BM + ((0 * 8 + s) * 64 + lane) * 16);
#pragma unroll
            for (int rt = 0; rt < 8; ++rt) { I0[rt] = (f32x4){0.f, 0.f, 0.f, 0.f};
                if (rt < 7) {
#pragma unroll
                    for (int s = 0; s < 8; ++s) fa[(rt + 1) & 1][s] = *(const LAS bf16x8_t*)(lds + SSM_OFF_BM + (((rt + 1) * 8 + s) * 64 + lane) * 16);
                }
                __builtin_amdgcn_sched_barrier(0);
#pragma unroll
                for (int s = 0; s < 8; ++s) I0[rt] = __builtin_amdgcn_mfma_f32_16x16x32_bf16(fa[rt & 1][s], uf[s], I0[rt], 0, 0, 0);
                __builtin_amdgcn_sched_barrier(0); }
#pragma unroll
            for (int s = 0; s < 8; ++s) uf[s] = *(const bf16x8_t*)((Ub + (256 + 2 * s) * 1024) + uoff);
#pragma unroll
            for (int s = 0; s < 8; ++s) fa[0][s] = *(const LAS bf16x8_t*)(lds + SSM_OFF_BM + ((0 * 8 + s) * 64 + lane) * 16);
#pragma unroll
            for (int rt = 0; rt < 8; ++rt) { I1[rt] = (f32x4){0.f, 0.f, 0.f, 0.f};
                if (rt < 7) {
#pragma unroll
                    for (int s = 0; s < 8; ++s) fa[(rt + 1) & 1][s] = *(const LAS bf16x8_t*)(lds + SSM_OFF_BM + (((rt + 1) * 8 + s) * 64 + lane) * 16);
                }
                __builtin_amdgcn_sched_barrier(0);
#pragma unroll
                for (int s = 0; s < 8; ++s) I1[rt] = __builtin_amdgcn_mfma_f32_16x16x32_bf16(fa[rt & 1][s], uf[s], I1[rt], 0, 0, 0);
                __builtin_amdgcn_sched_barrier(0); }
        }
#pragma unroll
        for (int rt = 0; rt < 8; ++rt) { const f32x4 an = PN[(rt * 16 + (15 - n)) * 4 + q];
            f32x4 t0 = cmul2(an, I0[rt]), t1 = cmul2(an, I1[rt]);
            t0 = t0 + dpp4<0x128>(t0); t0 = t0 + dpp4<0x124>(t0); t0 = t0 + dpp4<0x122>(t0); t0 = t0 + dpp4<0x121>(t0);
            t1 = t1 + dpp4<0x128>(t1); t1 = t1 + dpp4<0x124>(t1); t1 = t1 + dpp4<0x122>(t1); t1 = t1 + dpp4<0x121>(t1);
            const f32x4 e = cmul2(A16(rt), t0) + t1;
            if (n == 0) *(LAS f32x4*)(lds + SSM_OFF_EX + wave * 512 + (rt * 4 + q) * 16) = e; }
        __syncthreads();
#undef QQ
#define QQ qb_
        int tqb = tid; asm volatile("" : "+v"(tqb));
        const int laneb = tqb & 63, nb_ = laneb & 15, qb_ = laneb >> 4;
        unsigned uoffb = (unsigned)((16 * nb_ + (laneb >> 5)) * 1024 + 8 * ((laneb >> 4) & 1)), eoffb = (unsigned)(16 * nb_ * 1024 + 4 * qb_);
        f32x4 carry[8];
#pragma unroll
        for (int rt = 0; rt < 8; ++rt) carry[rt] = (f32x4){0.f, 0.f, 0.f, 0.f};
        for (int m = 0; m < seg; ++m) {
#pragma unroll
            for (int rt = 0; rt < 8; ++rt) { const f32x4 a16 = A16(rt); const f32x4 a32 = cmul2(a16, a16); const f32x4 e = *(const LAS f32x4*)(lds + SSM_OFF_EX + (wave - seg + m) * 512 + (rt * 4 + qb_) * 16);
                carry[rt] = cmul2(a32, carry[rt]) + e; }
        }
        __syncthreads();
        const f32x4 dv = *(const f32x4*)(dsk + g * 16 + 4 * qb_);
#pragma unroll
        for (int rt = 0; rt < 8; ++rt) *(LAS f32x4*)(lds + SSM_OFF_BM + wave * 8192 + (rt * 64 + laneb) * 16) = I1[rt];
#pragma unroll
        for (int batch = 0; batch < 2; ++batch) {
            f32x4 (&I)[8] = I0;
            asm volatile("" : "+v"(uoffb), "+v"(eoffb));
            if (batch == 1) {
#pragma unroll
                for (int rt = 0; rt < 8; ++rt) { I0[rt] = *(const LAS f32x4*)(lds + SSM_OFF_BM + wave * 8192 + (rt * 64 + laneb) * 16); carry[rt] = *(const LAS f32x4*)(lds + SSM_OFF_EX + wave * 512 + (rt * 4 + qb_) * 16); }
            }
#pragma unroll
            for (int rt = 0; rt < 8; ++rt) I[rt] = I[rt] + cmul2(PW[(0 * 8 + rt) * 4 + qb_], dpp4<0x111>(I[rt]));
#pragma unroll
            for (int rt = 0; rt < 8; ++rt) I[rt] = I[rt] + cmul2(PW[(1 * 8 + rt) * 4 + qb_], dpp4<0x112>(I[rt]));
#pragma unroll
            for (int rt = 0; rt < 8; ++rt) I[rt] = I[rt] + cmul2(PW[(2 * 8 + rt) * 4 + qb_], dpp4<0x114>(I[rt]));
#pragma unroll
            for (int rt = 0; rt < 8; ++rt) I[rt] = I[rt] + cmul2(PW[(3 * 8 + rt) * 4 + qb_], dpp4<0x118>(I[rt]));
            bf16x8_t sf[4];
#pragma unroll
            for (int s = 0; s < 4; ++s) {
                const f32x4 p0 = dpp4<0x111>(I[2 * s]) + cmul2(PN[((2 * s) * 16 + nb_) * 4 + qb_], carry[2 * s]);
                const f32x4 p1 = dpp4<0x111>(I[2 * s + 1]) + cmul2(PN[((2 * s + 1) * 16 + nb_) * 4 + qb_], carry[2 * s + 1]);
                const u32x4 w = (u32x4){pg8::cvt_pk_bf16(p0[0], p0[1]), pg8::cvt_pk_bf16(p0[2], p0[3]), pg8::cvt_pk_bf16(p1[0], p1[1]), pg8::cvt_pk_bf16(p1[2], p1[3])};
                sf[s] = __builtin_bit_cast(bf16x8_t, w);
            }
            if (batch == 0) {
#pragma unroll
                for (int rt = 0; rt < 8; ++rt) { const f32x4 last = (f32x4){__shfl(I[rt][0], 15, 16), __shfl(I[rt][1], 15, 16), __shfl(I[rt][2], 15, 16), __shfl(I[rt][3], 15, 16)};
                    const f32x4 cn = cmul2(A16(rt), carry[rt]) + last; if (nb_ == 0) *(LAS f32x4*)(lds + SSM_OFF_EX + wave * 512 + (rt * 4 + qb_) * 16) = cn; }
            }
            bf16x8_t uf[8];
#pragma unroll
            for (int s = 0; s < 8; ++s) uf[s] = *(const bf16x8_t*)((Ub + (batch * 256 + 2 * s) * 1024) + uoffb);
            uint2 uwv[16]; bf16x8_t fc[4], kt[16];
#define SSM_LDC(ii) do { _Pragma("unroll") for (int s = 0; s < 4; ++s) fc[s] = *(const LAS bf16x8_t*)(lds + SSM_OFF_CM + (((ii) * 4 + s) * 64 + laneb) * 16); } while (0)
#define SSM_LDK(f) (*(const LAS bf16x8_t*)(lds + SSM_OFF_KT + (((f) + 1 - (laneb >> 5)) * 256 + (laneb & 15) * 16 + 8 * ((laneb >> 4) & 1)) * 2))
#pragma unroll
            for (int i = 0; i < 4; ++i) uwv[i] = *(const uint2*)((Ub + (batch * 256 + i) * 1024) + eoffb);
            SSM_LDC(0); kt[0] = SSM_LDK(0);
#pragma unroll
            for (int i = 0; i < 16; ++i) {
                __builtin_amdgcn_sched_barrier(0);
                f32x4 acc = (f32x4){0.f, 0.f, 0.f, 0.f};
#pragma unroll
                for (int s = 0; s < 4; ++s) acc = __builtin_amdgcn_mfma_f32_16x16x32_bf16(fc[s], sf[s], acc, 0, 0, 0);
                __builtin_amdgcn_sched_barrier(0);
                if (i + 1 < 16) { SSM_LDC(i + 1); kt[i + 1] = SSM_LDK(i + 1); }
                if (i + 4 < 16) uwv[i + 4] = *(const uint2*)((Ub + (batch * 256 + i + 4) * 1024) + eoffb);
                __builtin_amdgcn_sched_barrier(0);
#pragma unroll
                for (int s = 0; s <= i / 2; ++s) acc = __builtin_amdgcn_mfma_f32_16x16x32_bf16(kt[i - 2 * s], uf[s], acc, 0, 0, 0);
                const uint2 uw = uwv[i];
                const float y[4] = {acc[0] + dv[0] * pg8::bflo(uw.x), acc[1] + dv[1] * pg8::bfhi(uw.x), acc[2] + dv[2] * pg8::bflo(uw.y), acc[3] + dv[3] * pg8::bfhi(uw.y)};
                float ge[4];
#pragma unroll
                for (int r = 0; r < 4; ++r) ge[r] = y[r] * pg8::sigm(1.5957691216057308f * (y[r] + 0.044715f * y[r] * y[r] * y[r]));
                *(uint2*)((Gb + (batch * 256 + i) * 1024) + eoffb) = make_uint2(pg8::cvt_pk_bf16(ge[0], ge[1]), pg8::cvt_pk_bf16(ge[2], ge[3]));
                __builtin_amdgcn_sched_barrier(0);
            }
#undef SSM_LDC
#undef SSM_LDK
        }
#undef A16
#undef QQ
    }
}

template <class Epi> __device__ __forceinline__ void run_gemm(LAS unsigned char* lds, const bf16_t* A, const bf16_t* Bt, int N, const Epi& E, int G, const int tid) {
    pg8::Gemm g{A, Bt, MTOK, N, 1024}; pg8::StaticOrder S; S.init(MTOK, N, G, (int)blockIdx.x);
    pg8::gemm_phase<Epi, pg8::StaticOrder, true, true>(lds, g, S, E, tid);
}
__global__ void __launch_bounds__(NWAVES * 64, 2) mega_fwd(Args args) {
    extern __shared__ __attribute__((aligned(16))) unsigned char lds_raw[];
    LAS unsigned char* lds = (LAS unsigned char*)lds_raw;
    const int G = gridDim.x, bx = blockIdx.x, vcu = (G % 8 == 0) ? (bx % 8) * (G / 8) + bx / 8 : bx;
    const int wave = __builtin_amdgcn_readfirstlane((int)threadIdx.x >> 6);
#define TID() (wave * 64 + lane_id_fresh())
    unsigned char* ws = args.ws;
    bf16_t* WB = (bf16_t*)(ws + WS_W); bf16_t* HB = (bf16_t*)(ws + WS_HB);
    bf16_t* B1 = (bf16_t*)(ws + WS_B1); bf16_t* B2 = (bf16_t*)(ws + WS_B2); bf16_t* B3 = (bf16_t*)(ws + WS_B3); bf16_t* B4 = (bf16_t*)(ws + WS_B4); bf16_t* YB = (bf16_t*)(ws + WS_Y);
    float* P = (float*)(ws + WS_P); float* cumloc = (float*)(ws + WS_CUMLOC); float* ctot = (float*)(ws + WS_CTOT);
    const int lo = args.ph_lo, hi = args.ph_hi;
#define IN(k) (lo <= (k) && (k) < hi)
    { const int t_ = TID(); if (t_ < 64) ((LAS unsigned*)(lds + MISC_OFF))[t_] = 0u; __syncthreads(); }
    XcdBarrier bar; bar.bar = (unsigned*)ws; bar.x = 0; bar.st = nullptr;
    if (hi - lo > 1) bar = xcd_barrier_post((unsigned*)ws, (volatile LAS unsigned*)(lds + MISC_OFF + 32), TID());
    if (lo < 0) cg::this_grid().sync();
#define SEAM(k) do { if (IN(k) && IN((k) + 1)) xcd_barrier(bar, TID()); } while (0)
    if (IN(0)) { p0_prologue(args, lds, vcu, G, TID()); ssm_tables(args, lds, vcu, G, TID()); } SEAM(0);
    if (IN(1)) { pg8::EpiConvIn E{P, B1, B2}; run_gemm(lds, HB, WB + (size_t)W_C0IN * 1024, 3072, E, G, TID()); } SEAM(1);
    if (IN(2)) { conv_phase(lds, B1, B2, args.in[3], args.in[4], args.in[5], args.in[6], YB, vcu, G, TID()); } SEAM(2);
    if (IN(3)) { pg8::EpiOut E{HB, P, args.out, 0}; run_gemm(lds, YB, WB + (size_t)W_C0OUT * 1024, 1024, E, G, TID()); } SEAM(3);
    if (IN(4)) { pg8::EpiFoxIn E{P, B1, B3, B4, B2, args.in[10], args.in[11]}; run_gemm(lds, HB, WB + (size_t)W_FIN * 1024, 4096, E, G, TID());
                 fcum_phase(lds, HB, WB + (size_t)W_FF * 1024, P, args.in[9], cumloc, ctot, vcu, G, TID()); } SEAM(4);
    if (IN(5)) { const attn_body::AttnTensors AT{(const attn_body::bf16*)B1, (const attn_body::bf16*)B3, (const attn_body::bf16*)B4, (const attn_body::bf16*)B2, (attn_body::bf16*)YB, cumloc, ctot, args.in[10], args.in[11]};
                 const attn_body::StaticOrder S(G, bx); attn_body::attn_phase<attn_body::StaticOrder>((char*)lds_raw, AT, S, TID()); } SEAM(5);
    if (IN(6)) { pg8::EpiOut E{HB, P, args.out, 0}; run_gemm(lds, YB, WB + (size_t)W_FOUT * 1024, 1024, E, G, TID()); } SEAM(6);
    if (IN(7)) { pg8::EpiSsmIn E{P, B1, B2}; run_gemm(lds, HB, WB + (size_t)W_SIN * 1024, 2048, E, G, TID()); } SEAM(7);
    if (IN(8)) { ssm_phase(lds, ws, B1, args.in[21], B3, vcu, G, TID()); } SEAM(8);
    if (IN(10)) { pg8::EpiGlu E{B3, B2, args.in[23], YB}; run_gemm(lds, B3, WB + (size_t)W_SGLU * 1024, 1024, E, G, TID()); } SEAM(10);
    if (IN(11)) { pg8::EpiOut E{HB, P, args.out, 0}; run_gemm(lds, YB, WB + (size_t)W_SOUT * 1024, 1024, E, G, TID()); } SEAM(11);
    if (IN(12)) { pg8::EpiConvIn E{P, B1, B2}; run_gemm(lds, HB, WB + (size_t)W_C1IN * 1024, 3072, E, G, TID()); } SEAM(12);
    if (IN(13)) { conv_phase(lds, B1, B2, args.in[3] + (size_t)CONV_K * 1024, args.in[4] + 1024, args.in[5] + 1024, args.in[6] + 1024, YB, vcu, G, TID()); } SEAM(13);
    if (IN(14)) { pg8::EpiOut E{HB, P, args.out, 1}; run_gemm(lds, YB, WB + (size_t)W_C1OUT * 1024, 1024, E, G, TID()); }
#undef IN
#undef SEAM
}

#ifndef MK_ONE_LAUNCH
#define MK_ONE_LAUNCH 1
#endif
constexpr int N_PHASES = 15;
extern "C" void kernel_launch(void* const* d_in, const int* in_sizes, int n_in, void* d_out, int out_size, void* d_ws, size_t ws_size, hipStream_t stream) {
    static int grid = 0;
    if (grid == 0) {
        if (n_in != 25 || out_size != MTOK * DMODEL || ws_size < WS_END) { fprintf(stderr, "kernel_launch: unexpected shapes (n_in %d, out %d, ws %zu)\n", n_in, out_size, ws_size); grid = -1; return; }
        int dev = 0, cus = 0, per_cu = 0;
        if (hipGetDevice(&dev) != hipSuccess || hipDeviceGetAttribute(&cus, hipDeviceAttributeMultiprocessorCount, dev) != hipSuccess) { grid = -1; return; }
        if (hipFuncSetAttribute((const void*)mega_fwd, hipFuncAttributeMaxDynamicSharedMemorySize, LDS_BYTES) != hipSuccess) { fprintf(stderr, "kernel_launch: hipFuncSetAttribute failed\n"); grid = -1; return; }
        if (hipOccupancyMaxActiveBlocksPerMultiprocessor(&per_cu, (const void*)mega_fwd, NWAVES * 64, LDS_BYTES) != hipSuccess || per_cu < 1) { fprintf(stderr, "kernel_launch: occupancy query says %d blocks per CU\n", per_cu); grid = -1; (void)hipGetLastError(); return; }
        grid = cus;
    }
    if (grid < 0) return;
    if (hipMemsetAsync(d_ws, 0, 16384, stream) != hipSuccess) { fprintf(stderr, "kernel_launch: memset failed\n"); return; }
    Args a{};
    for (int i = 0; i < 25; ++i) a.in[i] = (const float*)d_in[i];
    a.out = (float*)d_out; a.ws = (unsigned char*)d_ws;
#if MK_ONE_LAUNCH
    a.ph_lo = 0; a.ph_hi = N_PHASES;
    void* kargs[] = {&a};
    const hipError_t e = hipLaunchCooperativeKernel((const void*)mega_fwd, dim3(grid), dim3(NWAVES * 64), kargs, LDS_BYTES, stream);
    if (e != hipSuccess) fprintf(stderr, "kernel_launch: cooperative launch failed: %s (grid %d)\n", hipGetErrorString(e), grid);
#else
    for (int p = 0; p < N_PHASES; ++p) { a.ph_lo = p; a.ph_hi = p + 1; hipLaunchKernelGGL(mega_fwd, dim3(grid), dim3(NWAVES * 64), LDS_BYTES, stream, a); }
#endif
}
```

Before: 836.3 us.

## Split persistent grid into two independent batch halves with separate barriers

When the grid is 256 blocks, the cooperative kernel is divided into two 128-block halves, each handling half the batch with its own XCD barrier, so grid-wide barriers only span half the CUs. Prologue weight-transpose work is split between the halves, coordinated through a pair of flag waits. The SSM table setup is also rewritten to compute powers by repeated complex multiplication in one wave instead of per-entry exp/sincos, with padded LDS strides to avoid bank conflicts. This adds cross-half flag dependencies, and each half has less parallel work per GEMM phase.

```diff
diff --git a/kernel.hip b/kernel.hip
--- a/kernel.hip
+++ b/kernel.hip
@@ -524,11 +524,11 @@
 struct AttnTensors { const bf16* Q; const bf16* K; const bf16* V; const bf16* SG; bf16* O; const float* cumloc; const float* ctot; const float* qg; const float* kg; };
 struct AttnUnit { int bh; int qb; };
 struct StaticOrder {
-  int vcu, G;
-  __device__ __forceinline__ explicit StaticOrder(int grid,int block):vcu((grid%8==0)?(block%8)*(grid/8)+block/8:block),G(grid){}
+  int vcu, G, nb;
+  __device__ __forceinline__ explicit StaticOrder(int grid,int block,int nbatch):vcu((grid%8==0)?(block%8)*(grid/8)+block/8:block),G(grid),nb(nbatch){}
   __device__ __forceinline__ bool next(int i,AttnUnit&u)const{
-    if(G==256){ if(i>=4)return false; const int s=vcu&1; u.bh=vcu>>1; u.qb=(i==0)?s:(i==1)?7-s:(i==2)?3-s:4+s; return true; }
-    const int id=vcu+i*G; if(id>=BATCH*NHEAD*NQB)return false; u.bh=id/NQB; u.qb=id%NQB; return true; }
+    if(G==2*nb*NHEAD){ if(i>=4)return false; const int s=vcu&1; u.bh=vcu>>1; u.qb=(i==0)?s:(i==1)?7-s:(i==2)?3-s:4+s; return true; }
+    const int id=vcu+i*G; if(id>=nb*NHEAD*NQB)return false; u.bh=id/NQB; u.qb=id%NQB; return true; }
   __device__ __forceinline__ void a_ready(const AttnUnit&)const{}
   __device__ __forceinline__ void done(const AttnUnit&)const{}
 };
@@ -599,17 +599,16 @@
     if ((++_sp & 255u) == 0u) { if (xb_ld(&(bar)[XB_TMO])) break; if (_sp > XB_SPIN_CAP) { atomicAdd(&(bar)[XB_TMO], 1u); break; } } } } while (0)
 
 struct XcdBarrier {
-    unsigned* bar; unsigned x;
+    unsigned* bar; unsigned x; unsigned gsz;
     volatile LAS unsigned* st;
 };
 
-__device__ __forceinline__ XcdBarrier xcd_barrier_post(unsigned* bar, volatile LAS unsigned* st, const int tid) {
-    XcdBarrier b; b.bar = bar; b.x = xb_xcc_id(); b.st = st;
+__device__ __forceinline__ XcdBarrier xcd_barrier_post(unsigned* bar, volatile LAS unsigned* st, const int tid, unsigned gsz) {
+    XcdBarrier b; b.bar = bar; b.x = xb_xcc_id(); b.st = st; b.gsz = gsz;
     if (tid == 0) (void)xb_add(&bar[XB_XCNT(b.x)], 1u);
     return b;
 }
-__device__ __forceinline__ void xcd_barrier_complete(unsigned* bar, unsigned x, unsigned& nloc, unsigned& nx) {
-    const unsigned G = gridDim.x * gridDim.y * gridDim.z;
+__device__ __forceinline__ void xcd_barrier_complete(unsigned* bar, unsigned x, unsigned& nloc, unsigned& nx, const unsigned G) {
     unsigned sum, cnt, mine, sp = 0u;
     for (;;) {
         sum = 0u; cnt = 0u; mine = 0u;
@@ -629,7 +628,7 @@
         unsigned* bar = b.bar;
         __builtin_amdgcn_s_waitcnt(0);
         unsigned nloc = b.st[0], nx = b.st[1];
-        if (nloc == 0u) { xcd_barrier_complete(bar, b.x, nloc, nx); b.st[0] = nloc; b.st[1] = nx; }
+        if (nloc == 0u) { xcd_barrier_complete(bar, b.x, nloc, nx, b.gsz); b.st[0] = nloc; b.st[1] = nx; }
         const unsigned old = xb_add(&bar[XB_XSUB(b.x)], 1u);
         const unsigned gen = old / nloc;
         if (old + 1u == (gen + 1u) * nloc) {
@@ -679,18 +678,19 @@
         for (int h = 0; h < 2; ++h) { u32x4 o; o.x = pk2(v[8 * h][e], v[8 * h + 1][e]); o.y = pk2(v[8 * h + 2][e], v[8 * h + 3][e]); o.z = pk2(v[8 * h + 4][e], v[8 * h + 5][e]); o.w = pk2(v[8 * h + 6][e], v[8 * h + 7][e]);
             *(u32x4*)(d + 8 * h) = o; } }
 }
-__device__ __forceinline__ void p0_prologue(const Args& a, LAS unsigned char* lds, int vcu, int G, const int tid) {
+constexpr int P0_I3072 = 16 * 3072 / 64, P0_NITEMS = 2 * (16 * 3072 / 64) + 5 * (16 * 1024 / 64) + 16 * 4096 / 64 + 16 * 2048 / 64;
+__device__ __forceinline__ void p0_prologue(const Args& a, LAS unsigned char* lds, int vcu, int G, const int tid, const int item_lo, const int item_hi, const bool do_wf, const int row_lo, const int row_hi) {
     const int lane = tid & 63, wave = __builtin_amdgcn_readfirstlane(tid >> 6);
     const int gw = vcu * NWAVES + wave, NGW = G * NWAVES;
     bf16_t* WB = (bf16_t*)(a.ws + WS_W);
     const float* ng = a.in[1];
     constexpr int I3072 = 16 * 3072 / 64, I1024 = 16 * 1024 / 64, I4096 = 16 * 4096 / 64, I2048 = 16 * 2048 / 64;
-    constexpr int NITEMS = 2 * I3072 + 5 * I1024 + I4096 + I2048;
+    const int NITEMS = item_hi - item_lo;
     const int nfull = NITEMS / NGW, nloop = nfull + ((NITEMS - nfull * NGW) + G * NWAVES - 1) / (G * NWAVES);
     for (int k = 0; k < nloop; ++k) {
         const int it = k < nfull ? k * NGW + gw : nfull * NGW + (k - nfull) * NGW + vcu + G * wave;
         if (it >= NITEMS) continue;
-        int r = it;
+        int r = it + item_lo;
         if (r < I3072) { p0_transpose_item(a.in[2], 3072, 3072, ng, WB + (size_t)W_C0IN * 1024, 1, r, lane); continue; } r -= I3072;
         if (r < I1024) { p0_transpose_item(a.in[7], 1024, 1024, nullptr, WB + (size_t)W_C0OUT * 1024, 0, r, lane); continue; } r -= I1024;
         if (r < I4096) { p0_transpose_item(a.in[8], 4112, 4096, ng + 1024, WB + (size_t)W_FIN * 1024, 2, r, lane); continue; } r -= I4096;
@@ -701,9 +701,9 @@
         if (r < I3072) { p0_transpose_item(a.in[2] + (size_t)1024 * 3072, 3072, 3072, ng + 3072, WB + (size_t)W_C1IN * 1024, 1, r, lane); continue; } r -= I3072;
         p0_transpose_item(a.in[7] + (size_t)1024 * 1024, 1024, 1024, nullptr, WB + (size_t)W_C1OUT * 1024, 0, r, lane);
     }
-    for (int e = vcu * 512 + tid; e < 16 * 1024; e += G * 512) { const int n = e >> 10, k = e & 1023; WB[(size_t)(W_FF + n) * 1024 + k] = (bf16_t)f2bf_(a.in[8][(size_t)k * 4112 + 4096 + n] * ng[1024 + k]); }
+    if (do_wf) for (int e = vcu * 512 + tid; e < 16 * 1024; e += G * 512) { const int n = e >> 10, k = e & 1023; WB[(size_t)(W_FF + n) * 1024 + k] = (bf16_t)f2bf_(a.in[8][(size_t)k * 4112 + 4096 + n] * ng[1024 + k]); }
     bf16_t* hb = (bf16_t*)(a.ws + WS_HB); float* P = (float*)(a.ws + WS_P);
-    for (int m0 = 4 * gw; m0 < MTOK; m0 += 4 * NGW) {
+    for (int m0 = row_lo + 4 * gw; m0 < row_hi; m0 += 4 * NGW) {
         f32x4 v[4][4];
 #pragma unroll
         for (int r = 0; r < 4; ++r)
@@ -718,14 +718,14 @@
             if (lane < 4) ((f32x4*)(P + (size_t)(m0 + r) * 16))[lane] = (f32x4){lane == 0 ? s : 0.f, 0.f, 0.f, 0.f}; }
     }
 }
-__device__ __forceinline__ void conv_phase(LAS unsigned char* lds, const bf16_t* U, const bf16_t* SG, const float* cw, const float* cb, const float* lg, const float* lb, bf16_t* Y, int vcu, int G, const int tid) {
+__device__ __forceinline__ void conv_phase(LAS unsigned char* lds, const bf16_t* U, const bf16_t* SG, const float* cw, const float* cb, const float* lg, const float* lb, bf16_t* Y, int vcu, int G, const int tid, const int mtok) {
     const int lane = tid & 63, wave = __builtin_amdgcn_readfirstlane(tid >> 6);
     f32x2 w[CONV_K];
 #pragma unroll
     for (int j = 0; j < CONV_K; ++j) w[j] = *(const f32x2*)(cw + (size_t)j * 1024 + 2 * tid);
     const f32x2 bias = *(const f32x2*)(cb + 2 * tid);
     LAS float* tile = (LAS float*)lds;
-    for (int unit = vcu; unit < MTOK / 32; unit += G) {
+    for (int unit = vcu; unit < mtok / 32; unit += G) {
         const int t0 = unit * 32, seq0 = t0 & ~(SEQ - 1);
 
         f32x2 out[32];
@@ -780,11 +780,11 @@
         __syncthreads();
     }
 }
-__device__ __forceinline__ void fcum_phase(LAS unsigned char* lds, const bf16_t* hb, const bf16_t* Wf, const float* P, const float* fbias, float* cumloc, float* ctot, int vcu, int G, const int tid) {
+__device__ __forceinline__ void fcum_phase(LAS unsigned char* lds, const bf16_t* hb, const bf16_t* Wf, const float* P, const float* fbias, float* cumloc, float* ctot, int vcu, int G, const int tid, const int mtok) {
     const int lane = tid & 63, wave = __builtin_amdgcn_readfirstlane(tid >> 6);
     LAS float* part = (LAS float*)lds;
     LAS float* lf = part + 2 * 64 * 17;
-    for (int ch = vcu; ch < MTOK / 64; ch += G) {
+    for (int ch = vcu; ch < mtok / 64; ch += G) {
         f32x4 pq[2][4];
 #pragma unroll
         for (int e = 0; e < 2; ++e) { const f32x4* pp = (const f32x4*)(P + (size_t)(ch * 64 + ((tid + 512 * e) >> 4)) * 16); pq[e][0] = pp[0]; pq[e][1] = pp[1]; pq[e][2] = pp[2]; pq[e][3] = pp[3]; }
@@ -834,48 +834,58 @@
     const float* c_re = a.in[19]; const float* c_im = a.in[20];
     LAS float* pw = (LAS float*)lds;
     LAS float* bb = pw + 17 * 64 * 2;
-    LAS float* big = bb + 64 * 16 * 2;
+    LAS float* big = bb + 64 * 17 * 2;
     LAS float* cc = big + 21 * 64 * 2;
+    LAS float* zz = cc + 16 * 65 * 2;
     for (int unit = vcu; unit < 4 * NGRP; unit += G) {
         const int g = unit >> 2, sub = unit & 3;
         __syncthreads();
-        const double dt = exp((double)log_dt[g]);
-        for (int job = tid; job < 38 * 64; job += 512) { const int li = job >> 6, p = job & 63;
-            const int l = li < 17 ? li : (li < 22 ? (16 << (li - 17)) : 16 * (li - 22));
-            const double are = a_re[g * 64 + p], aim = a_im[g * 64 + p];
-            double ang = aim * dt * (double)l; ang -= 6.283185307179586 * rint(ang * 0.15915494309189535);
-            const float mag = expf((float)(are * dt * (double)l)); float sn, cs; sincosf((float)ang, &sn, &cs);
-            LAS float* d = li < 17 ? pw + (li * 64 + p) * 2 : big + ((li - 17) * 64 + p) * 2; d[0] = mag * cs; d[1] = mag * sn; }
-        for (int job = tid; job < 1024; job += 512) { cc[job * 2] = c_re[(size_t)g * 1024 + job]; cc[job * 2 + 1] = c_im[(size_t)g * 1024 + job]; }
-        for (int job = tid; job < 1024; job += 512) { const int p = job >> 4, c = job & 15;
+        if (tid < 64) {
+            const int p = tid; const double dt = exp((double)log_dt[g]);
             const float are = a_re[g * 64 + p], aim = a_im[g * 64 + p], x = are * (float)dt;
             double ang = (double)aim * dt; ang -= 6.283185307179586 * rint(ang * 0.15915494309189535);
             float sn, cs, sh, ch; sincosf((float)ang, &sn, &cs); sincosf(0.5f * (float)ang, &sh, &ch);
-            const float em1 = expm1f(x), nr = em1 * cs - 2.0f * sh * sh, ni = (em1 + 1.0f) * sn, den = are * are + aim * aim;
-            const float zr = (nr * are + ni * aim) / den, zi = (ni * are - nr * aim) / den;
-            const float br = b_re[(size_t)(g * 64 + p) * 16 + c], bi = b_im[(size_t)(g * 64 + p) * 16 + c];
-            bb[(p * 16 + c) * 2] = zr * br - zi * bi; bb[(p * 16 + c) * 2 + 1] = zr * bi + zi * br; }
+            const float em1 = expm1f(x), mag = em1 + 1.0f, abr = mag * cs, abi = mag * sn;
+            const float nr = em1 * cs - 2.0f * sh * sh, ni = mag * sn, den = are * are + aim * aim;
+            zz[p * 2] = (nr * are + ni * aim) / den; zz[p * 2 + 1] = (ni * are - nr * aim) / den;
+            float pr = 1.0f, pi = 0.0f;
+#pragma unroll
+            for (int l = 0; l <= 16; ++l) { pw[(l * 64 + p) * 2] = pr; pw[(l * 64 + p) * 2 + 1] = pi; const float t = pr * abr - pi * abi; pi = pr * abi + pi * abr; pr = t; }
+            float qr = pw[(16 * 64 + p) * 2], qi = pw[(16 * 64 + p) * 2 + 1]; const float ar16 = qr, ai16 = qi;
+#pragma unroll
+            for (int d = 0; d < 5; ++d) { big[(d * 64 + p) * 2] = qr; big[(d * 64 + p) * 2 + 1] = qi; const float t = qr * qr - qi * qi; qi = 2.0f * qr * qi; qr = t; }
+            qr = 1.0f; qi = 0.0f;
+#pragma unroll
+            for (int n = 0; n < 16; ++n) { big[((5 + n) * 64 + p) * 2] = qr; big[((5 + n) * 64 + p) * 2 + 1] = qi; const float t = qr * ar16 - qi * ai16; qi = qr * ai16 + qi * ar16; qr = t; }
+        } else {
+            for (int job = tid - 64; job < 1024; job += 448) { const int c = job >> 6, p = job & 63; cc[(c * 65 + p) * 2] = c_re[(size_t)g * 1024 + job]; cc[(c * 65 + p) * 2 + 1] = c_im[(size_t)g * 1024 + job]; }
+        }
+        __syncthreads();
+        for (int job = tid; job < 1024; job += 512) { const int p = job >> 4, c = job & 15; const float zr = zz[p * 2], zi = zz[p * 2 + 1];
+            const float br = b_re[(size_t)g * 1024 + job], bi = b_im[(size_t)g * 1024 + job];
+            bb[(p * 17 + c) * 2] = zr * br - zi * bi; bb[(p * 17 + c) * 2 + 1] = zr * bi + zi * br; }
         __syncthreads();
         unsigned char* gb = a.ws + WS_SSM + (size_t)g * SSM_GS;
         for (int job = tid; job < 1024; job += 512) {
             const int fl = job >> 6, l = job & 63, rt = 2 * sub + (fl >> 3), s = fl & 7, R = 16 * rt + (l & 15), p = R >> 1, part = R & 1, j = 2 * s + (l >> 5), c0 = 8 * ((l >> 4) & 1);
             const float pr = pw[((15 - j) * 64 + p) * 2], pi = pw[((15 - j) * 64 + p) * 2 + 1]; float v[8];
 #pragma unroll
-            for (int e = 0; e < 8; ++e) { const float xr = bb[(p * 16 + c0 + e) * 2], xi = bb[(p * 16 + c0 + e) * 2 + 1]; v[e] = part ? (pr * xi + pi * xr) : (pr * xr - pi * xi); }
+            for (int e = 0; e < 8; ++e) { const float xr = bb[(p * 17 + c0 + e) * 2], xi = bb[(p * 17 + c0 + e) * 2 + 1]; v[e] = part ? (pr * xi + pi * xr) : (pr * xr - pi * xi); }
             *(u32x4*)(gb + SSM_OFF_BM + ((rt * 8 + s) * 64 + l) * 16) = (u32x4){pk2(v[0], v[1]), pk2(v[2], v[3]), pk2(v[4], v[5]), pk2(v[6], v[7])}; }
         for (int job = tid; job < 1024; job += 512) {
             const int fl = job >> 6, l = job & 63, i = 4 * sub + (fl >> 2), s = fl & 3, c = l & 15, q = l >> 4; float v[8];
 #pragma unroll
             for (int e = 0; e < 8; ++e) { const int R = 16 * (2 * s + (e >> 2)) + 4 * q + (e & 3), p = R >> 1, part = R & 1;
-                const float cr = cc[(c * 64 + p) * 2], ci = cc[(c * 64 + p) * 2 + 1], pr = pw[((i + 1) * 64 + p) * 2], pi = pw[((i + 1) * 64 + p) * 2 + 1];
+                const float cr = cc[(c * 65 + p) * 2], ci = cc[(c * 65 + p) * 2 + 1], pr = pw[((i + 1) * 64 + p) * 2], pi = pw[((i + 1) * 64 + p) * 2 + 1];
                 v[e] = part ? -(cr * pi + ci * pr) : (cr * pr - ci * pi); }
             *(u32x4*)(gb + SSM_OFF_CM + ((i * 4 + s) * 64 + l) * 16) = (u32x4){pk2(v[0], v[1]), pk2(v[2], v[3]), pk2(v[4], v[5]), pk2(v[6], v[7])}; }
         for (int idx = sub + 4 * tid; idx < 17 * 256; idx += 2048) {
             const int lagi = idx >> 8, c = (idx >> 4) & 15, c2 = idx & 15; float acc = 0.f;
-            if (lagi > 0)
+            if (lagi > 0) {
 #pragma unroll 16
-            for (int p = 0; p < 64; ++p) { const float cr = cc[(c * 64 + p) * 2], ci = cc[(c * 64 + p) * 2 + 1], pr = pw[((lagi - 1) * 64 + p) * 2], pi = pw[((lagi - 1) * 64 + p) * 2 + 1];
-                const float tr = cr * pr - ci * pi, ti = cr * pi + ci * pr; acc += tr * bb[(p * 16 + c2) * 2] - ti * bb[(p * 16 + c2) * 2 + 1]; }
+                for (int p = 0; p < 64; ++p) { const float cr = cc[(c * 65 + p) * 2], ci = cc[(c * 65 + p) * 2 + 1], pr = pw[((lagi - 1) * 64 + p) * 2], pi = pw[((lagi - 1) * 64 + p) * 2 + 1];
+                    const float tr = cr * pr - ci * pi, ti = cr * pi + ci * pr; acc += tr * bb[(p * 17 + c2) * 2] - ti * bb[(p * 17 + c2) * 2 + 1]; }
+            }
             *(bf16_t*)(gb + SSM_OFF_KT + idx * 2) = (bf16_t)f2bf_(acc); }
         if (sub == 0) for (int job = tid; job < 21 * 32; job += 512) {
             const int d = job >> 5, rt = (job >> 2) & 7, q = job & 3, p0 = 8 * rt + 2 * q;
@@ -886,10 +896,10 @@
 }
 constexpr int SSM_OFF_EX = SSM_GS;
 static_assert(SSM_OFF_EX + 8 * 128 * 4 <= MISC_OFF, "ssm exchange area");
-__device__ __forceinline__ void ssm_phase(LAS unsigned char* lds, unsigned char* ws, const bf16_t* U, const float* dsk, bf16_t* GO, int vcu, int G, const int tid) {
+__device__ __forceinline__ void ssm_phase(LAS unsigned char* lds, unsigned char* ws, const bf16_t* U, const float* dsk, bf16_t* GO, int vcu, int G, const int tid, const int nsub) {
     const int lane = tid & 63, wave = __builtin_amdgcn_readfirstlane(tid >> 6), n = lane & 15, q = lane >> 4;
-    for (int unit = vcu; unit < 4 * NGRP; unit += G) {
-        const int g = unit >> 2, sub = unit & 3;
+    for (int unit = vcu; unit < nsub * NGRP; unit += G) {
+        const int g = unit / nsub, sub = unit % nsub;
         __syncthreads();
         { const unsigned char* gb = ws + WS_SSM + (size_t)g * SSM_GS;
           constexpr int NFULL = SSM_GS / 8192, TAIL = SSM_GS - NFULL * 8192; u32x4 tv[NFULL + 1];
@@ -1032,8 +1042,8 @@
     }
 }
 
-template <class Epi> __device__ __forceinline__ void run_gemm(LAS unsigned char* lds, const bf16_t* A, const bf16_t* Bt, int N, const Epi& E, int G, const int tid) {
-    pg8::Gemm g{A, Bt, MTOK, N, 1024}; pg8::StaticOrder S; S.init(MTOK, N, G, (int)blockIdx.x);
+template <class Epi> __device__ __forceinline__ void run_gemm(LAS unsigned char* lds, const bf16_t* A, const bf16_t* Bt, int N, const Epi& E, int G, const int tid, const int mtok, const int lb) {
+    pg8::Gemm g{A, Bt, mtok, N, 1024}; pg8::StaticOrder S; S.init(mtok, N, G, lb);
     pg8::gemm_phase<Epi, pg8::StaticOrder, true, true>(lds, g, S, E, tid);
 }
 __global__ void __launch_bounds__(NWAVES * 64, 2) mega_fwd(Args args) {
@@ -1042,33 +1052,46 @@
     const int G = gridDim.x, bx = blockIdx.x, vcu = (G % 8 == 0) ? (bx % 8) * (G / 8) + bx / 8 : bx;
     const int wave = __builtin_amdgcn_readfirstlane((int)threadIdx.x >> 6);
 #define TID() (wave * 64 + lane_id_fresh())
+    const int NH = (G == 256) ? 2 : 1, hh = NH == 2 ? (bx >> 3) & 1 : 0, lb = NH == 2 ? ((bx >> 4) << 3) | (bx & 7) : bx, GL = G / NH;
+    const int vcl = (GL % 8 == 0) ? (lb % 8) * (GL / 8) + lb / 8 : lb, ML = MTOK / NH, BL = BATCH / NH;
     unsigned char* ws = args.ws;
-    bf16_t* WB = (bf16_t*)(ws + WS_W); bf16_t* HB = (bf16_t*)(ws + WS_HB);
-    bf16_t* B1 = (bf16_t*)(ws + WS_B1); bf16_t* B2 = (bf16_t*)(ws + WS_B2); bf16_t* B3 = (bf16_t*)(ws + WS_B3); bf16_t* B4 = (bf16_t*)(ws + WS_B4); bf16_t* YB = (bf16_t*)(ws + WS_Y);
-    float* P = (float*)(ws + WS_P); float* cumloc = (float*)(ws + WS_CUMLOC); float* ctot = (float*)(ws + WS_CTOT);
+    bf16_t* WB = (bf16_t*)(ws + WS_W);
+    const size_t ro = (size_t)hh * ML;
+    bf16_t* HB = (bf16_t*)(ws + WS_HB) + ro * 1024;
+    bf16_t* B1 = (bf16_t*)(ws + WS_B1) + ro * 1024; bf16_t* B2 = (bf16_t*)(ws + WS_B2) + ro * 1024; bf16_t* B3 = (bf16_t*)(ws + WS_B3) + ro * 1024; bf16_t* B4 = (bf16_t*)(ws + WS_B4) + ro * 1024; bf16_t* YB = (bf16_t*)(ws + WS_Y) + ro * 1024;
+    float* P = (float*)(ws + WS_P) + ro * 16; float* cumloc = (float*)(ws + WS_CUMLOC) + (size_t)hh * BL * NHEADS * SEQ; float* ctot = (float*)(ws + WS_CTOT) + (size_t)hh * (ML / 64) * 16;
+    float* outp = args.out + ro * 1024;
     const int lo = args.ph_lo, hi = args.ph_hi;
 #define IN(k) (lo <= (k) && (k) < hi)
     { const int t_ = TID(); if (t_ < 64) ((LAS unsigned*)(lds + MISC_OFF))[t_] = 0u; __syncthreads(); }
-    XcdBarrier bar; bar.bar = (unsigned*)ws; bar.x = 0; bar.st = nullptr;
-    if (hi - lo > 1) bar = xcd_barrier_post((unsigned*)ws, (volatile LAS unsigned*)(lds + MISC_OFF + 32), TID());
+    XcdBarrier bar; bar.bar = (unsigned*)ws + hh * 4096; bar.x = 0; bar.st = nullptr; bar.gsz = 0;
+    if (hi - lo > 1) bar = xcd_barrier_post((unsigned*)ws + hh * 4096, (volatile LAS unsigned*)(lds + MISC_OFF + 32), TID(), (unsigned)GL);
     if (lo < 0) cg::this_grid().sync();
 #define SEAM(k) do { if (IN(k) && IN((k) + 1)) xcd_barrier(bar, TID()); } while (0)
-    if (IN(0)) { p0_prologue(args, lds, vcu, G, TID()); ssm_tables(args, lds, vcu, G, TID()); } SEAM(0);
-    if (IN(1)) { pg8::EpiConvIn E{P, B1, B2}; run_gemm(lds, HB, WB + (size_t)W_C0IN * 1024, 3072, E, G, TID()); } SEAM(1);
-    if (IN(2)) { conv_phase(lds, B1, B2, args.in[3], args.in[4], args.in[5], args.in[6], YB, vcu, G, TID()); } SEAM(2);
-    if (IN(3)) { pg8::EpiOut E{HB, P, args.out, 0}; run_gemm(lds, YB, WB + (size_t)W_C0OUT * 1024, 1024, E, G, TID()); } SEAM(3);
-    if (IN(4)) { pg8::EpiFoxIn E{P, B1, B3, B4, B2, args.in[10], args.in[11]}; run_gemm(lds, HB, WB + (size_t)W_FIN * 1024, 4096, E, G, TID());
-                 fcum_phase(lds, HB, WB + (size_t)W_FF * 1024, P, args.in[9], cumloc, ctot, vcu, G, TID()); } SEAM(4);
+    unsigned* const flg = (unsigned*)ws + 3 * 4096;
+#define FLAG_WAIT(w) do { if (TID() == 0) { XB_SPIN(xb_ld(flg + (w)) == 0u, bar.bar); } } while (0)
+#define FLAG_SET(w) do { if (lb == 0 && TID() == 0) __hip_atomic_store(flg + (w), 1u, __ATOMIC_RELAXED, __HIP_MEMORY_SCOPE_AGENT); } while (0)
+    if (IN(0)) {
+        if (NH == 2) { if (hh == 0) p0_prologue(args, lds, vcl, GL, TID(), 0, P0_I3072, false, 0, ML);
+                       else { p0_prologue(args, lds, vcl, GL, TID(), P0_I3072, P0_NITEMS, true, ML, 2 * ML); ssm_tables(args, lds, vcl, GL, TID()); } }
+        else { p0_prologue(args, lds, vcu, G, TID(), 0, P0_NITEMS, true, 0, MTOK); ssm_tables(args, lds, vcu, G, TID()); }
+    }
+    if (IN(0) && IN(1)) { if (NH == 2 && hh == 1) FLAG_WAIT(0); xcd_barrier(bar, TID()); if (NH == 2) FLAG_SET(64 * hh); }
+    if (IN(1)) { pg8::EpiConvIn E{P, B1, B2}; run_gemm(lds, HB, WB + (size_t)W_C0IN * 1024, 3072, E, GL, TID(), ML, lb); } SEAM(1);
+    if (IN(2)) { conv_phase(lds, B1, B2, args.in[3], args.in[4], args.in[5], args.in[6], YB, vcl, GL, TID(), ML); } if (NH == 2 && hh == 0 && IN(2) && IN(3)) FLAG_WAIT(64); SEAM(2);
+    if (IN(3)) { pg8::EpiOut E{HB, P, outp, 0}; run_gemm(lds, YB, WB + (size_t)W_C0OUT * 1024, 1024, E, GL, TID(), ML, lb); } SEAM(3);
+    if (IN(4)) { pg8::EpiFoxIn E{P, B1, B3, B4, B2, args.in[10], args.in[11]}; run_gemm(lds, HB, WB + (size_t)W_FIN * 1024, 4096, E, GL, TID(), ML, lb);
+                 fcum_phase(lds, HB, WB + (size_t)W_FF * 1024, P, args.in[9], cumloc, ctot, vcl, GL, TID(), ML); } SEAM(4);
     if (IN(5)) { const attn_body::AttnTensors AT{(const attn_body::bf16*)B1, (const attn_body::bf16*)B3, (const attn_body::bf16*)B4, (const attn_body::bf16*)B2, (attn_body::bf16*)YB, cumloc, ctot, args.in[10], args.in[11]};
-                 const attn_body::StaticOrder S(G, bx); attn_body::attn_phase<attn_body::StaticOrder>((char*)lds_raw, AT, S, TID()); } SEAM(5);
-    if (IN(6)) { pg8::EpiOut E{HB, P, args.out, 0}; run_gemm(lds, YB, WB + (size_t)W_FOUT * 1024, 1024, E, G, TID()); } SEAM(6);
-    if (IN(7)) { pg8::EpiSsmIn E{P, B1, B2}; run_gemm(lds, HB, WB + (size_t)W_SIN * 1024, 2048, E, G, TID()); } SEAM(7);
-    if (IN(8)) { ssm_phase(lds, ws, B1, args.in[21], B3, vcu, G, TID()); } SEAM(8);
-    if (IN(10)) { pg8::EpiGlu E{B3, B2, args.in[23], YB}; run_gemm(lds, B3, WB + (size_t)W_SGLU * 1024, 1024, E, G, TID()); } SEAM(10);
-    if (IN(11)) { pg8::EpiOut E{HB, P, args.out, 0}; run_gemm(lds, YB, WB + (size_t)W_SOUT * 1024, 1024, E, G, TID()); } SEAM(11);
-    if (IN(12)) { pg8::EpiConvIn E{P, B1, B2}; run_gemm(lds, HB, WB + (size_t)W_C1IN * 1024, 3072, E, G, TID()); } SEAM(12);
-    if (IN(13)) { conv_phase(lds, B1, B2, args.in[3] + (size_t)CONV_K * 1024, args.in[4] + 1024, args.in[5] + 1024, args.in[6] + 1024, YB, vcu, G, TID()); } SEAM(13);
-    if (IN(14)) { pg8::EpiOut E{HB, P, args.out, 1}; run_gemm(lds, YB, WB + (size_t)W_C1OUT * 1024, 1024, E, G, TID()); }
+                 const attn_body::StaticOrder S(GL, lb, BL); attn_body::attn_phase<attn_body::StaticOrder>((char*)lds_raw, AT, S, TID()); } SEAM(5);
+    if (IN(6)) { pg8::EpiOut E{HB, P, outp, 0}; run_gemm(lds, YB, WB + (size_t)W_FOUT * 1024, 1024, E, GL, TID(), ML, lb); } SEAM(6);
+    if (IN(7)) { pg8::EpiSsmIn E{P, B1, B2}; run_gemm(lds, HB, WB + (size_t)W_SIN * 1024, 2048, E, GL, TID(), ML, lb); } SEAM(7);
+    if (IN(8)) { ssm_phase(lds, ws, B1, args.in[21], B3, vcl, GL, TID(), BL * 4 / NWAVES); } SEAM(8);
+    if (IN(10)) { pg8::EpiGlu E{B3, B2, args.in[23], YB}; run_gemm(lds, B3, WB + (size_t)W_SGLU * 1024, 1024, E, GL, TID(), ML, lb); } SEAM(10);
+    if (IN(11)) { pg8::EpiOut E{HB, P, outp, 0}; run_gemm(lds, YB, WB + (size_t)W_SOUT * 1024, 1024, E, GL, TID(), ML, lb); } SEAM(11);
+    if (IN(12)) { pg8::EpiConvIn E{P, B1, B2}; run_gemm(lds, HB, WB + (size_t)W_C1IN * 1024, 3072, E, GL, TID(), ML, lb); } SEAM(12);
+    if (IN(13)) { conv_phase(lds, B1, B2, args.in[3] + (size_t)CONV_K * 1024, args.in[4] + 1024, args.in[5] + 1024, args.in[6] + 1024, YB, vcl, GL, TID(), ML); } SEAM(13);
+    if (IN(14)) { pg8::EpiOut E{HB, P, outp, 1}; run_gemm(lds, YB, WB + (size_t)W_C1OUT * 1024, 1024, E, GL, TID(), ML, lb); }
 #undef IN
 #undef SEAM
 }
@@ -1088,7 +1111,7 @@
         grid = cus;
     }
     if (grid < 0) return;
-    if (hipMemsetAsync(d_ws, 0, 16384, stream) != hipSuccess) { fprintf(stderr, "kernel_launch: memset failed\n"); return; }
+    if (hipMemsetAsync(d_ws, 0, 65536, stream) != hipSuccess) { fprintf(stderr, "kernel_launch: memset failed\n"); return; }
     Args a{};
     for (int i = 0; i < 25; ++i) a.in[i] = (const float*)d_in[i];
     a.out = (float*)d_out; a.ws = (unsigned char*)d_ws;
```

Measured after the change: 814.4 us. -2.6%, faster.
